# Performance work log

Hardware: AMD Instinct MI355X
Metric: run time of the kernel (lower is better)

## Reference

```python
"""One inference step (prompt group + sample group) of a hybrid autoregressive decoder.

Per layer (sandwich RMSNorm, parallel branches merged by learned sigmoid gates):
  u = RMSNorm(x)
  [ret q | ret k | ret v | ret gate | mla q-latent | mla kv-latent | mla rope key | mem q | 3 branch gates] = u @ w_in
  A = retention with per-head decay gamma_h = 1 - 2^(-5-h), chunkwise recurrent form, per-head RMS norm,
      swish output gate, then w_ret_o (to D_MODEL)
  B = multi-head latent attention: RMSNorm'd q / kv latents, per-head no-rope part from the latent,
      one shared rotary key, softmax over the causal past, then w_mla_o (to D_MODEL)
  C = cross-attention (4 heads) into 256 memory tokens, then w_x_o (to D_MODEL)
  h = x + RMSNorm((sig(gA)*A + sig(gB)*B + sig(gC)*C) @ w_out)
  y = h + RMSNorm(SwiGLU(RMSNorm(h)))

Inputs:
  x_prompt (BATCH, SEQ, D_MODEL), positions 0..SEQ-1
  x_sample (DEC_BATCH, DEC_SEQ, D_MODEL), positions PAST_LEN..PAST_LEN+DEC_SEQ-1
  mem_prompt (BATCH, N_MEM, D_MODEL)
  cache_ckv (DEPTH, N_POOL, PAGE_SIZE, MLA_KV_LORA)   paged normalised kv latents
  cache_kpe (DEPTH, N_POOL, PAGE_SIZE, MLA_D_ROPE)    paged rotary keys
  page_table (DEC_BATCH, PAST_LEN // PAGE_SIZE) int32
  state_ret (DEPTH, DEC_BATCH, RET_HEADS, RET_DK, RET_DV) retention state after position PAST_LEN-1
  cache_mem_k, cache_mem_v (DEPTH, DEC_BATCH, N_MEM, X_HEADS, X_HD)
  followed by the weights (leading DEPTH axis).

Returns the tuple:
  y_prompt          (BATCH, SEQ, D_MODEL)
  y_sample          (DEC_BATCH, DEC_SEQ, D_MODEL)
  new_ckv_prompt    (DEPTH, BATCH, SEQ, MLA_KV_LORA)
  new_kpe_prompt    (DEPTH, BATCH, SEQ, MLA_D_ROPE)
  new_ckv_sample    (DEPTH, DEC_BATCH, DEC_SEQ, MLA_KV_LORA)   rows for positions PAST_LEN..
  new_kpe_sample    (DEPTH, DEC_BATCH, DEC_SEQ, MLA_D_ROPE)
  new_ret_prompt    (DEPTH, BATCH, RET_HEADS, RET_DK, RET_DV)
  new_ret_sample    (DEPTH, DEC_BATCH, RET_HEADS, RET_DK, RET_DV)
  new_mem_k_prompt  (DEPTH, BATCH, N_MEM, X_HEADS, X_HD)
  new_mem_v_prompt  (DEPTH, BATCH, N_MEM, X_HEADS, X_HD)
"""
import functools
import jax, jax.numpy as jnp
from jax import lax

D_MODEL = 1024
BATCH = 8
SEQ = 2048
DEPTH = 1
DEC_BATCH = 128
DEC_SEQ = 4
PAST_LEN = 8192
PAGE_SIZE = 128

RET_HEADS = 4
RET_DK = 128
RET_DV = 256
RET_CHUNK = 128
MLA_HEADS = 8
MLA_Q_LORA = 384
MLA_KV_LORA = 256
MLA_D_NOPE = 128
MLA_D_ROPE = 64
MLA_D_V = 128
MLA_Q_BLOCK = 128
N_MEM = 256
X_HEADS = 4
X_HD = 64
N_BRANCH = 3
D_FF = -(-8 * D_MODEL // (3 * 256)) * 256
ROPE_BASE = 10000.0
RMS_EPS = 1e-6
IN_SIZES = (RET_HEADS * RET_DK, RET_HEADS * RET_DK, RET_HEADS * RET_DV, RET_HEADS * RET_DV,
            MLA_Q_LORA, MLA_KV_LORA, MLA_D_ROPE, X_HEADS * X_HD, N_BRANCH * D_MODEL)
D_IN = (2 * RET_HEADS * RET_DK + 2 * RET_HEADS * RET_DV + MLA_Q_LORA + MLA_KV_LORA
        + MLA_D_ROPE + X_HEADS * X_HD + N_BRANCH * D_MODEL)


def rms_norm(x, g):
    xf = x.astype(jnp.float32)
    y = xf * lax.rsqrt(jnp.mean(xf * xf, axis=-1, keepdims=True) + RMS_EPS)
    return (y * g.astype(jnp.float32)).astype(x.dtype)


def rope(x, pos):
    half = x.shape[-1] // 2
    inv = ROPE_BASE ** (-jnp.arange(half, dtype=jnp.float32) / half)
    ang = pos.astype(jnp.float32)[:, None] * inv[None, :]
    cos, sin = jnp.cos(ang)[:, None, :], jnp.sin(ang)[:, None, :]
    xf = x.astype(jnp.float32)
    x1, x2 = xf[..., :half], xf[..., half:]
    return jnp.concatenate([x1 * cos - x2 * sin, x1 * sin + x2 * cos], axis=-1).astype(x.dtype)


def split_cols(z):
    out, off = [], 0
    for n in IN_SIZES:
        out.append(z[..., off:off + n])
        off += n
    return out


def ret_log_gamma():
    return jnp.log1p(-jnp.exp2(-5.0 - jnp.arange(RET_HEADS, dtype=jnp.float32)))


def retention_chunk(q, k, v, s):
    L = q.shape[2]
    lg = ret_log_gamma()
    i = jnp.arange(L, dtype=jnp.float32)
    diff = i[:, None] - i[None, :]
    decay = jnp.where(diff[None] >= 0, jnp.exp(jnp.maximum(diff, 0.0)[None] * lg[:, None, None]), 0.0)
    q_dec = jnp.exp((i[None, :] + 1.0) * lg[:, None])
    k_dec = jnp.exp((L - 1.0 - i[None, :]) * lg[:, None])
    inner = jnp.einsum('bhid,bhjd->bhij', q, k) * decay
    o = (jnp.einsum('bhij,bhje->bhie', inner, v)
         + jnp.einsum('bhid,bhde->bhie', q * q_dec[None, :, :, None], s))
    s_new = (s * jnp.exp(L * lg)[None, :, None, None]
             + jnp.einsum('bhjd,bhje->bhde', k * k_dec[None, :, :, None], v))
    return o, s_new


def retention_prompt(q, k, v):
    b, S = q.shape[:2]
    nc = S // RET_CHUNK

    def to_chunks(t):
        return t.reshape(b, nc, RET_CHUNK, RET_HEADS, t.shape[-1]).transpose(1, 0, 3, 2, 4)

    def step(s, xs):
        qc, kc, vc = xs
        o, s = retention_chunk(qc, kc, vc, s)
        return s, o

    s0 = jnp.zeros((b, RET_HEADS, RET_DK, RET_DV), jnp.float32)
    s_fin, o = lax.scan(step, s0, (to_chunks(q), to_chunks(k), to_chunks(v)))
    o = o.transpose(1, 0, 3, 2, 4).reshape(b, S, RET_HEADS, RET_DV)
    return o, s_fin


def retention_sample(q, k, v, s0):
    tr = lambda t: t.transpose(0, 2, 1, 3)
    o, s = retention_chunk(tr(q), tr(k), tr(v), s0)
    return tr(o), s


def mla_prompt_attend(q_lat, q_pe, ckv, kpe):
    b, S = q_lat.shape[:2]
    nb = S // MLA_Q_BLOCK
    scale = (MLA_D_NOPE + MLA_D_ROPE) ** -0.5
    kpos = jnp.arange(S)

    def blk(xs):
        ql, qp, start = xs
        s = jnp.einsum('bqhl,bkl->bhqk', ql, ckv) + jnp.einsum('bqhr,bkr->bhqk', qp, kpe)
        qpos = start + jnp.arange(MLA_Q_BLOCK)
        mask = kpos[None, :] <= qpos[:, None]
        s = jnp.where(mask, s.astype(jnp.float32) * scale, -jnp.inf)
        p = jax.nn.softmax(s, axis=-1).astype(ckv.dtype)
        return jnp.einsum('bhqk,bkl->bqhl', p, ckv)

    def to_blocks(t):
        return t.reshape(b, nb, MLA_Q_BLOCK, *t.shape[2:]).swapaxes(0, 1)

    o = lax.map(blk, (to_blocks(q_lat), to_blocks(q_pe), jnp.arange(nb) * MLA_Q_BLOCK))
    return o.swapaxes(0, 1).reshape(b, S, MLA_HEADS, MLA_KV_LORA)


def mla_sample_attend(q_lat, q_pe, ckv_new, kpe_new, ckv_past, kpe_past):
    T = q_lat.shape[1]
    P = ckv_past.shape[1]
    scale = (MLA_D_NOPE + MLA_D_ROPE) ** -0.5
    s_past = (jnp.einsum('bqhl,bkl->bhqk', q_lat, ckv_past)
              + jnp.einsum('bqhr,bkr->bhqk', q_pe, kpe_past)).astype(jnp.float32) * scale
    s_new = (jnp.einsum('bqhl,bkl->bhqk', q_lat, ckv_new)
             + jnp.einsum('bqhr,bkr->bhqk', q_pe, kpe_new)).astype(jnp.float32) * scale
    causal = jnp.arange(T)[None, :] <= jnp.arange(T)[:, None]
    s_new = jnp.where(causal, s_new, -jnp.inf)
    p = jax.nn.softmax(jnp.concatenate([s_past, s_new], axis=-1), axis=-1)
    p_past = p[..., :P].astype(ckv_past.dtype)
    p_new = p[..., P:].astype(ckv_new.dtype)
    return (jnp.einsum('bhqk,bkl->bqhl', p_past, ckv_past)
            + jnp.einsum('bhqk,bkl->bqhl', p_new, ckv_new))


def mem_kv(mem, p):
    b, m, _ = mem.shape
    mn = rms_norm(mem, p['norm_mem'])
    k = (mn @ p['w_mem_k']).reshape(b, m, X_HEADS, X_HD)
    v = (mn @ p['w_mem_v']).reshape(b, m, X_HEADS, X_HD)
    return k, v


def mem_attend(q, mk, mv):
    s = jnp.einsum('bshd,bmhd->bhsm', q, mk).astype(jnp.float32) * (X_HD ** -0.5)
    p = jax.nn.softmax(s, axis=-1).astype(mv.dtype)
    return jnp.einsum('bhsm,bmhd->bshd', p, mv)


def decoder_layer(x, pos, mem_k, mem_v, p, ret_fn, mla_fn):
    b, s, _ = x.shape
    u = rms_norm(x, p['norm_mix_pre'])
    rq, rk, rv, rg, cq, ckv, kpe, xq, gates = split_cols(u @ p['w_in'])

    rq = rope(rq.reshape(b, s, RET_HEADS, RET_DK), pos).astype(jnp.float32)
    rk = rope(rk.reshape(b, s, RET_HEADS, RET_DK), pos).astype(jnp.float32) * (RET_DK ** -0.5)
    rv = rv.reshape(b, s, RET_HEADS, RET_DV).astype(jnp.float32)
    o_ret, ret_state = ret_fn(rq, rk, rv)
    o_ret = o_ret * lax.rsqrt(jnp.mean(o_ret * o_ret, axis=-1, keepdims=True) + RMS_EPS)
    o_ret = (jax.nn.silu(rg.astype(jnp.float32)) * o_ret.reshape(b, s, RET_HEADS * RET_DV)).astype(x.dtype)
    a_ret = o_ret @ p['w_ret_o']

    cq = rms_norm(cq, p['norm_q_lat'])
    q = (cq @ p['w_uq']).reshape(b, s, MLA_HEADS, MLA_D_NOPE + MLA_D_ROPE)
    q_nope, q_pe = q[..., :MLA_D_NOPE], rope(q[..., MLA_D_NOPE:], pos)
    q_lat = jnp.einsum('bshd,hld->bshl', q_nope, p['w_uk'])
    ckv = rms_norm(ckv, p['norm_kv_lat'])
    kpe = rope(kpe[:, :, None, :], pos)[:, :, 0, :]
    o_lat = mla_fn(q_lat, q_pe, ckv, kpe)
    o_mla = jnp.einsum('bshl,hld->bshd', o_lat, p['w_uv']).reshape(b, s, MLA_HEADS * MLA_D_V)
    a_mla = o_mla @ p['w_mla_o']

    o_x = mem_attend(xq.reshape(b, s, X_HEADS, X_HD), mem_k, mem_v).reshape(b, s, X_HEADS * X_HD)
    a_x = o_x @ p['w_x_o']

    g = jax.nn.sigmoid(gates.astype(jnp.float32)).reshape(b, s, N_BRANCH, D_MODEL)
    mixed = (g[:, :, 0] * a_ret + g[:, :, 1] * a_mla + g[:, :, 2] * a_x).astype(x.dtype)
    h = x + rms_norm(mixed @ p['w_out'], p['norm_mix_post'])
    f = rms_norm(h, p['norm_ffn_pre'])
    f = (jax.nn.silu(f @ p['w_ffn_gate']) * (f @ p['w_ffn_up'])) @ p['w_ffn_down']
    y = h + rms_norm(f, p['norm_ffn_post'])
    return y, ret_state, ckv, kpe


def setup_inputs(seed: int = 0) -> dict:
    key = jax.random.key(seed)
    ks = jax.random.split(key, 32)
    n_pages = PAST_LEN // PAGE_SIZE
    n_used = DEC_BATCH * n_pages
    n_pool = n_used + max(1, n_used // 4)

    def nrm(i, shape, scale=1.0):
        return jax.random.normal(ks[i], shape, jnp.float32) * scale

    def gain(i, n):
        return 1.0 + nrm(i, (DEPTH, n), 0.05)

    page_table = jax.random.permutation(ks[5], n_pool)[:n_used].reshape(DEC_BATCH, n_pages).astype(jnp.int32)
    return {
        'x_prompt': nrm(0, (BATCH, SEQ, D_MODEL)),
        'x_sample': nrm(1, (DEC_BATCH, DEC_SEQ, D_MODEL)),
        'mem_prompt': nrm(2, (BATCH, N_MEM, D_MODEL)),
        'cache_ckv': nrm(3, (DEPTH, n_pool, PAGE_SIZE, MLA_KV_LORA)),
        'cache_kpe': nrm(4, (DEPTH, n_pool, PAGE_SIZE, MLA_D_ROPE)),
        'page_table': page_table,
        'state_ret': nrm(6, (DEPTH, DEC_BATCH, RET_HEADS, RET_DK, RET_DV), 0.5),
        'cache_mem_k': nrm(7, (DEPTH, DEC_BATCH, N_MEM, X_HEADS, X_HD)),
        'cache_mem_v': nrm(8, (DEPTH, DEC_BATCH, N_MEM, X_HEADS, X_HD)),
        'norm_mix_pre': gain(9, D_MODEL),
        'norm_mix_post': gain(10, D_MODEL),
        'norm_ffn_pre': gain(11, D_MODEL),
        'norm_ffn_post': gain(12, D_MODEL),
        'norm_mem': gain(13, D_MODEL),
        'norm_q_lat': gain(14, MLA_Q_LORA),
        'norm_kv_lat': gain(15, MLA_KV_LORA),
        'w_in': nrm(16, (DEPTH, D_MODEL, D_IN), D_MODEL ** -0.5),
        'w_uq': nrm(17, (DEPTH, MLA_Q_LORA, MLA_HEADS * (MLA_D_NOPE + MLA_D_ROPE)), MLA_Q_LORA ** -0.5),
        'w_uk': nrm(18, (DEPTH, MLA_HEADS, MLA_KV_LORA, MLA_D_NOPE), MLA_KV_LORA ** -0.5),
        'w_uv': nrm(19, (DEPTH, MLA_HEADS, MLA_KV_LORA, MLA_D_V), MLA_KV_LORA ** -0.5),
        'w_mem_k': nrm(20, (DEPTH, D_MODEL, X_HEADS * X_HD), D_MODEL ** -0.5),
        'w_mem_v': nrm(21, (DEPTH, D_MODEL, X_HEADS * X_HD), D_MODEL ** -0.5),
        'w_ret_o': nrm(22, (DEPTH, RET_HEADS * RET_DV, D_MODEL), (RET_HEADS * RET_DV) ** -0.5),
        'w_mla_o': nrm(23, (DEPTH, MLA_HEADS * MLA_D_V, D_MODEL), (MLA_HEADS * MLA_D_V) ** -0.5),
        'w_x_o': nrm(24, (DEPTH, X_HEADS * X_HD, D_MODEL), (X_HEADS * X_HD) ** -0.5),
        'w_out': nrm(25, (DEPTH, D_MODEL, D_MODEL), D_MODEL ** -0.5),
        'w_ffn_gate': nrm(26, (DEPTH, D_MODEL, D_FF), D_MODEL ** -0.5),
        'w_ffn_up': nrm(27, (DEPTH, D_MODEL, D_FF), D_MODEL ** -0.5),
        'w_ffn_down': nrm(28, (DEPTH, D_FF, D_MODEL), D_FF ** -0.5),
    }


def reference(x_prompt, x_sample, mem_prompt, cache_ckv, cache_kpe, page_table, state_ret,
              cache_mem_k, cache_mem_v, norm_mix_pre, norm_mix_post, norm_ffn_pre, norm_ffn_post,
              norm_mem, norm_q_lat, norm_kv_lat, w_in, w_uq, w_uk, w_uv, w_mem_k, w_mem_v,
              w_ret_o, w_mla_o, w_x_o, w_out, w_ffn_gate, w_ffn_up, w_ffn_down):
    db = x_sample.shape[0]
    past_len = page_table.shape[1] * cache_ckv.shape[2]
    pos_p = jnp.arange(x_prompt.shape[1])
    pos_s = past_len + jnp.arange(x_sample.shape[1])

    y_prompt, y_sample = x_prompt, x_sample
    ckv_p_l, kpe_p_l, ckv_s_l, kpe_s_l = [], [], [], []
    ret_p_l, ret_s_l, mk_p_l, mv_p_l = [], [], [], []
    for l in range(DEPTH):
        p = dict(norm_mix_pre=norm_mix_pre[l], norm_mix_post=norm_mix_post[l],
                 norm_ffn_pre=norm_ffn_pre[l], norm_ffn_post=norm_ffn_post[l],
                 norm_mem=norm_mem[l], norm_q_lat=norm_q_lat[l], norm_kv_lat=norm_kv_lat[l],
                 w_in=w_in[l], w_uq=w_uq[l], w_uk=w_uk[l], w_uv=w_uv[l],
                 w_mem_k=w_mem_k[l], w_mem_v=w_mem_v[l], w_ret_o=w_ret_o[l],
                 w_mla_o=w_mla_o[l], w_x_o=w_x_o[l], w_out=w_out[l],
                 w_ffn_gate=w_ffn_gate[l], w_ffn_up=w_ffn_up[l], w_ffn_down=w_ffn_down[l])

        mk_p, mv_p = mem_kv(mem_prompt, p)
        y_prompt, ret_p, ckv_p, kpe_p = decoder_layer(
            y_prompt, pos_p, mk_p, mv_p, p, retention_prompt, mla_prompt_attend)

        ckv_past = cache_ckv[l][page_table].reshape(db, past_len, MLA_KV_LORA)
        kpe_past = cache_kpe[l][page_table].reshape(db, past_len, MLA_D_ROPE)
        ret_fn = functools.partial(retention_sample, s0=state_ret[l].astype(jnp.float32))
        mla_fn = functools.partial(mla_sample_attend, ckv_past=ckv_past, kpe_past=kpe_past)
        y_sample, ret_s, ckv_s, kpe_s = decoder_layer(
            y_sample, pos_s, cache_mem_k[l], cache_mem_v[l], p, ret_fn, mla_fn)

        ckv_p_l.append(ckv_p)
        kpe_p_l.append(kpe_p)
        ckv_s_l.append(ckv_s)
        kpe_s_l.append(kpe_s)
        ret_p_l.append(ret_p.astype(x_prompt.dtype))
        ret_s_l.append(ret_s.astype(state_ret.dtype))
        mk_p_l.append(mk_p)
        mv_p_l.append(mv_p)

    new_ckv_prompt = jnp.stack(ckv_p_l)
    new_kpe_prompt = jnp.stack(kpe_p_l)
    new_ckv_sample = jnp.stack(ckv_s_l)
    new_kpe_sample = jnp.stack(kpe_s_l)
    new_ret_prompt = jnp.stack(ret_p_l)
    new_ret_sample = jnp.stack(ret_s_l)
    new_mem_k_prompt = jnp.stack(mk_p_l)
    new_mem_v_prompt = jnp.stack(mv_p_l)
    return (y_prompt, y_sample, new_ckv_prompt, new_kpe_prompt, new_ckv_sample, new_kpe_sample,
            new_ret_prompt, new_ret_sample, new_mem_k_prompt, new_mem_v_prompt)
```

## Files before the change

kernel.hip:

```cpp
#include <hip/hip_runtime.h>
#include <cstdio>
#include <cstdint>

#ifndef PROBE_DUP
#define PROBE_DUP -1
#endif
#ifndef PROBE_SUB
#define PROBE_SUB 0xff
#endif
#ifndef MK_ONE_LAUNCH
#define MK_ONE_LAUNCH 1
#endif

#define LAS __attribute__((address_space(3)))
#define GAS __attribute__((address_space(1)))
#define DI __device__ __forceinline__
typedef float f32x4 __attribute__((ext_vector_type(4)));
typedef __bf16 bf16x2_t __attribute__((ext_vector_type(2)));
typedef float f32x2_t __attribute__((ext_vector_type(2)));
DI unsigned cvtpk(float lo, float hi) { f32x2_t v = {lo, hi}; bf16x2_t b = __builtin_convertvector(v, bf16x2_t); return __builtin_bit_cast(unsigned, b); }

namespace {
constexpr int DM = 1024, NB = 8, SEQ = 2048, NP = NB * SEQ, DB = 128, DS = 4, NS = DB * DS, NT = NP + NS;
constexpr int PAST = 8192, PAGE = 128, NPAGES = PAST / PAGE;
constexpr int RH = 4, RDK = 128, RDV = 256;
constexpr int MH = 8, QL = 384, KVL = 256, DNOPE = 128, DROPE = 64, DVH = 128, DQH = DNOPE + DROPE;
constexpr int NMEM = 256, XH = 4, XHD = 64;
constexpr int DFF = 2816, DIN = 7104, ZLD = 7168;
constexpr int C_RQ = 0, C_RK = 512, C_RV = 1024, C_RG = 2048, C_CQ = 3072, C_CKV = 3456, C_KPE = 3712, C_XQ = 3776, C_G = 4032;
constexpr float EPS = 1e-6f;
constexpr int NPOS = SEQ + DS;
constexpr int NTHREADS = 512, NWAVES = 8;
constexpr int LDS_BYTES = 147456;
constexpr int MISC_OFF = 147456 - 256;

constexpr size_t O_YP = 0, O_YS = O_YP + (size_t)NP * DM, O_CKVP = O_YS + (size_t)NS * DM, O_KPEP = O_CKVP + (size_t)NP * KVL,
                 O_CKVS = O_KPEP + (size_t)NP * DROPE, O_KPES = O_CKVS + (size_t)NS * KVL, O_RETP = O_KPES + (size_t)NS * DROPE,
                 O_RETS = O_RETP + (size_t)NB * RH * RDK * RDV, O_MKP = O_RETS + (size_t)DB * RH * RDK * RDV, O_MVP = O_MKP + (size_t)NB * NMEM * 256,
                 O_END = O_MVP + (size_t)NB * NMEM * 256;

constexpr size_t al256(size_t x) { return (x + 255) & ~(size_t)255; }
constexpr size_t WS_CTL = 0, CTL_BYTES = 1u << 20;
constexpr size_t WS_COSA = WS_CTL + CTL_BYTES;
constexpr size_t WS_SINA = WS_COSA + al256((size_t)NPOS * 64 * 4);
constexpr size_t WS_COSB = WS_SINA + al256((size_t)NPOS * 64 * 4);
constexpr size_t WS_SINB = WS_COSB + al256((size_t)NPOS * 32 * 4);
constexpr size_t WS_U = WS_SINB + al256((size_t)NPOS * 32 * 4);
constexpr size_t WS_MN = WS_U + (size_t)NT * DM * 4;
constexpr size_t WS_Z = WS_MN + (size_t)NB * NMEM * DM * 4;
constexpr size_t WS_RQ = WS_Z + (size_t)NT * ZLD * 4;
constexpr size_t WS_RK = WS_RQ + (size_t)NT * 512 * 4;
constexpr size_t WS_CQN = WS_RK + (size_t)NT * 512 * 4;
constexpr size_t WS_CKVN = WS_CQN + (size_t)NT * QL * 4;
constexpr size_t WS_KPER = WS_CKVN + (size_t)NT * KVL * 4;
constexpr size_t WS_Q = WS_KPER + (size_t)NT * DROPE * 4;
constexpr size_t WS_QLAT = WS_Q + (size_t)NT * 1536 * 4;
constexpr size_t WS_QPE = WS_QLAT + (size_t)NT * 2048 * 4;
constexpr size_t WS_ORET = WS_QPE + (size_t)NT * 512 * 4;
constexpr size_t WS_OLAT = WS_ORET + (size_t)NT * 1024 * 4;
constexpr size_t WS_OX = WS_OLAT + (size_t)NT * 2048 * 4;
constexpr size_t WS_OMLA = WS_OX + (size_t)NT * 256 * 4;
constexpr size_t WS_ORETN = WS_OMLA + (size_t)NT * 1024 * 4;
constexpr size_t WS_ARET = WS_ORETN + (size_t)NT * 1024 * 4;
constexpr size_t WS_AMLA = WS_ARET + (size_t)NT * 1024 * 4;
constexpr size_t WS_AX = WS_AMLA + (size_t)NT * 1024 * 4;
constexpr size_t WS_MIX = WS_AX + (size_t)NT * 1024 * 4;
constexpr size_t WS_HP = WS_MIX + (size_t)NT * 1024 * 4;
constexpr size_t WS_H = WS_HP + (size_t)NT * 1024 * 4;
constexpr size_t WS_F = WS_H + (size_t)NT * 1024 * 4;
constexpr size_t WS_GG = WS_F + (size_t)NT * 1024 * 4;
constexpr size_t WS_UP = WS_GG + (size_t)NT * DFF * 4;
constexpr size_t WS_ACT = WS_UP + (size_t)NT * DFF * 4;
constexpr size_t WS_FO = WS_ACT + (size_t)NT * DFF * 4;
constexpr size_t WS_F32_END = WS_FO + (size_t)NT * 1024 * 4;
constexpr size_t WS_WIN_T = al256(WS_F32_END);
constexpr size_t WS_WMKV_T = WS_WIN_T + (size_t)ZLD * 1024 * 2;
constexpr size_t WS_WUQ_T = WS_WMKV_T + (size_t)512 * 1024 * 2;
constexpr size_t WS_WRO_T = WS_WUQ_T + (size_t)1536 * 384 * 2;
constexpr size_t WS_WMO_T = WS_WRO_T + (size_t)1024 * 1024 * 2;
constexpr size_t WS_WXO_T = WS_WMO_T + (size_t)1024 * 1024 * 2;
constexpr size_t WS_WO_T = WS_WXO_T + (size_t)1024 * 256 * 2;
constexpr size_t WS_WGU_T = WS_WO_T + (size_t)1024 * 1024 * 2;
constexpr size_t WS_WD_T = WS_WGU_T + (size_t)5632 * 1024 * 2;
constexpr size_t WS_UB = WS_WD_T + (size_t)1024 * 2816 * 2;
constexpr size_t WS_MNB = WS_UB + (size_t)NT * 1024 * 2;
constexpr size_t WS_CQNB = WS_MNB + (size_t)2048 * 1024 * 2;
constexpr size_t WS_ORETNB = WS_CQNB + (size_t)NT * 384 * 2;
constexpr size_t WS_OMLAB = WS_ORETNB + (size_t)NT * 1024 * 2;
constexpr size_t WS_OXB = WS_OMLAB + (size_t)NT * 1024 * 2;
constexpr size_t WS_MIXB = WS_OXB + (size_t)NT * 256 * 2;
constexpr size_t WS_FB = WS_MIXB + (size_t)NT * 1024 * 2;
constexpr size_t WS_ACTB = WS_FB + (size_t)NT * 1024 * 2;
constexpr size_t WS_WUK_T = WS_ACTB + (size_t)NT * 2816 * 2;
constexpr size_t WS_WUV_T = WS_WUK_T + (size_t)1024 * 256 * 2;
constexpr size_t WS_CKVNB = WS_WUV_T + (size_t)1024 * 256 * 2;
constexpr size_t WS_KPERB = WS_CKVNB + (size_t)NT * 256 * 2;
constexpr size_t WS_XQB = WS_KPERB + (size_t)NT * 64 * 2;
constexpr size_t WS_MKB = WS_XQB + (size_t)NT * 256 * 2;
constexpr size_t WS_MVT = WS_MKB + (size_t)2048 * 256 * 2;
constexpr size_t WS_KN = WS_MVT + (size_t)2048 * 256 * 2;
constexpr size_t WS_VT = WS_KN + (size_t)NP * 1024 * 2;
constexpr size_t WS_QB = WS_VT + (size_t)NP * 1024 * 2;
constexpr size_t WS_RQT = WS_QB + (size_t)NT * 1536 * 2;
constexpr size_t WS_RKT = WS_RQT + (size_t)NP * 512 * 2;
constexpr size_t WS_RKTT = WS_RKT + (size_t)NP * 512 * 2;
constexpr size_t WS_RVT = WS_RKTT + (size_t)NP * 512 * 2;
constexpr size_t WS_UT = WS_RVT + (size_t)NT * 1024 * 2;
constexpr size_t WS_SPT = WS_UT + (size_t)512 * 32768 * 4;
constexpr size_t WS_QLATB = WS_SPT + (size_t)512 * 32768 * 2;
constexpr size_t WS_PO = WS_QLATB + (size_t)NS * 2048 * 2;
constexpr size_t WS_PML = WS_PO + (size_t)DB * 2 * 32 * 256 * 4;
constexpr size_t WS_PART = al256(WS_PML + (size_t)DB * 2 * 32 * 2 * 4);
constexpr size_t WS_QPEB_ = WS_PART + (size_t)11 * 512 * 1024 * 4;
constexpr size_t WS_QPEB = al256(WS_QPEB_ + 0 * WS_PML + (size_t)DB * 2 * 32 * 2 * 4);
constexpr size_t WS_SGB = WS_QPEB + (size_t)NT * 512 * 2;
constexpr size_t WS_SRGB = WS_SGB + (size_t)NT * 3072 * 2;
constexpr size_t WS_T0B = WS_SRGB + (size_t)NT * 1024 * 2;
constexpr size_t WS_T1B = WS_T0B + (size_t)NT * 1024 * 2;
constexpr size_t WS_WUKB = WS_T1B + (size_t)NT * 1024 * 2;
constexpr size_t WS_END = WS_WUKB + (size_t)8 * 256 * 128 * 2;

constexpr int CW_BAR = 4096;

#define XB_TMO      128
#define XB_XCNT(j)  (256  + 64 * (j))
#define XB_XSUB(j)  (1280 + 64 * (j))
#define XB_XGEN(j)  (2304 + 64 * (j))
#define XB_TOP      3328
#define XB_TOPGEN   3392
#define XCD_BAR_WORDS 3456
#define XB_SPIN_CAP (1u << 25)

DI unsigned xb_ld(unsigned* p)              { return __hip_atomic_load(p, __ATOMIC_RELAXED, __HIP_MEMORY_SCOPE_AGENT); }
DI unsigned xb_add(unsigned* p, unsigned v) { return __hip_atomic_fetch_add(p, v, __ATOMIC_RELAXED, __HIP_MEMORY_SCOPE_AGENT); }
DI unsigned xb_xcc_id() { return (unsigned)__builtin_amdgcn_s_getreg((3 << 11) | 20) & 0xFu; }
#define XB_SPIN(cond, bar) do { unsigned _sp = 0; while (cond) { __builtin_amdgcn_s_sleep(1); \
    if ((++_sp & 255u) == 0u) { if (xb_ld(&(bar)[XB_TMO])) break; if (_sp > XB_SPIN_CAP) { atomicAdd(&(bar)[XB_TMO], 1u); break; } } } } while (0)

struct XcdBarrier { unsigned* bar; unsigned x; volatile LAS unsigned* st; };

DI XcdBarrier xcd_barrier_post(unsigned* bar, volatile LAS unsigned* st) {
    XcdBarrier b; b.bar = bar; b.x = xb_xcc_id(); b.st = st;
    if (threadIdx.x == 0) (void)xb_add(&bar[XB_XCNT(b.x)], 1u);
    return b;
}
DI void xcd_barrier_complete(unsigned* bar, unsigned x, unsigned& nloc, unsigned& nx) {
    const unsigned G = gridDim.x * gridDim.y * gridDim.z;
    unsigned sum, cnt, mine, sp = 0u;
    for (;;) {
        sum = 0u; cnt = 0u; mine = 0u;
#pragma unroll
        for (unsigned j = 0; j < 16; ++j) { const unsigned c = xb_ld(&bar[XB_XCNT(j)]); sum += c; cnt += (c > 0u) ? 1u : 0u; mine = (j == x) ? c : mine; }
        if (sum == G) break;
        __builtin_amdgcn_s_sleep(1);
        if ((++sp & 255u) == 0u) { if (xb_ld(&bar[XB_TMO])) break; if (sp > XB_SPIN_CAP) { atomicAdd(&bar[XB_TMO], 1u); break; } }
    }
    nloc = mine > 0u ? mine : 1u; nx = cnt > 0u ? cnt : 1u;
}
DI void xcd_barrier(const XcdBarrier& b) {
    asm volatile("s_waitcnt vmcnt(0)" ::: "memory");
    __syncthreads();
    if (threadIdx.x == 0) {
        unsigned* bar = b.bar;
        __builtin_amdgcn_s_waitcnt(0);
        unsigned nloc = b.st[0], nx = b.st[1];
        if (nloc == 0u) { xcd_barrier_complete(bar, b.x, nloc, nx); b.st[0] = nloc; b.st[1] = nx; }
        const unsigned old = xb_add(&bar[XB_XSUB(b.x)], 1u);
        const unsigned gen = old / nloc;
        if (old + 1u == (gen + 1u) * nloc) {
            __builtin_amdgcn_fence(__ATOMIC_RELEASE, "agent");
            asm volatile("s_waitcnt vmcnt(0)" ::: "memory");
            const unsigned og = xb_add(&bar[XB_TOP], 1u);
            const unsigned tg = og / nx;
            if (og + 1u == (tg + 1u) * nx) xb_add(&bar[XB_TOPGEN], 1u);
            else XB_SPIN(xb_ld(&bar[XB_TOPGEN]) == tg, bar);
            __builtin_amdgcn_fence(__ATOMIC_ACQUIRE, "agent");
            xb_add(&bar[XB_XGEN(b.x)], 1u);
            asm volatile("s_waitcnt vmcnt(0)" ::: "memory");
        } else {
            XB_SPIN(xb_ld(&bar[XB_XGEN(b.x)]) == gen, bar);
            __builtin_amdgcn_fence(__ATOMIC_ACQUIRE, "agent");
            asm volatile("s_waitcnt vmcnt(0)" ::: "memory");
        }
    }
    __syncthreads();
}

DI float wave_sum(float v) {
#pragma unroll
    for (int o = 1; o < 64; o <<= 1) v += __shfl_xor(v, o);
    return v;
}
DI float wave_max(float v) {
#pragma unroll
    for (int o = 1; o < 64; o <<= 1) v = fmaxf(v, __shfl_xor(v, o));
    return v;
}
DI float sigmoidf_(float x) { return 1.f / (1.f + expf(-x)); }
DI float siluf_(float x) { return x / (1.f + expf(-x)); }
DI int pos_index(int row) { return row < NP ? (row & (SEQ - 1)) : SEQ + ((row - NP) & (DS - 1)); }
DI float lg_gamma(int h) { return h == 0 ? -0.03174869831458027f : h == 1 ? -0.015748356968139112f : h == 2 ? -0.007843177461025892f : -0.003913899321136329f; }


namespace pg8 {
typedef unsigned short bf16_t;
typedef short bf16x8 __attribute__((ext_vector_type(8)));
typedef unsigned u32x4 __attribute__((ext_vector_type(4)));
typedef unsigned u32x2 __attribute__((ext_vector_type(2)));
constexpr int BM = 256, BK = 64, HALF = 128, HTB = HALF * BK * 2, STAGE_BYTES = 8 * HTB, NXCD = 8, WGM = 8;
__host__ __device__ __forceinline__ int lds_byte(int r, int c) { const int st = (r >> 4) * 2 + (c >> 5), rr = r & 15, cc = c & 31, ob = rr * 64 + cc * 2; return st * 1024 + (ob ^ (((ob >> 9) & 1) << 5)); }
__host__ __device__ __forceinline__ void stage_rc(int b, int& R, int& C) { const int st = b / 1024, sb = b % 1024, swz = sb ^ (((sb >> 9) & 1) << 5); R = (st >> 1) * 16 + swz / 64; C = (st & 1) * 32 + (swz % 64) / 2; }
__host__ __device__ __forceinline__ int perm32(int rho) { const int n = rho >> 4, i = rho & 15; return 8 * (i >> 2) + 4 * n + (i & 3); }
struct Unit { int pm, pn, ks; };
struct Gemm { const bf16_t* A; const bf16_t* Bt; int M, N, K, lda, ldb, ksl; };
struct StaticOrder {
    int nM, nN, nwg, G, c;
    __host__ __device__ void init(int M, int N, int G_, int c_) { nM = M / BM; nN = N / BM; nwg = nM * nN; G = G_; c = c_; }
    __host__ __device__ bool next(int i, Unit& u) const {
        const long L = (long)i * G + c; if (L >= nwg) return false;
        int wgid = (int)L; { const int q = nwg / NXCD, r = nwg % NXCD, xcd = wgid % NXCD, off = wgid / NXCD; wgid = (xcd < r ? xcd * (q + 1) : r * (q + 1) + (xcd - r) * q) + off; }
        const int nig = WGM * nN, gid = wgid / nig, fm = gid * WGM, gsz = (nM - fm) < WGM ? (nM - fm) : WGM;
        u.pm = fm + ((wgid % nig) % gsz); u.pn = (wgid % nig) / gsz; u.ks = 0; return true;
    }
    __device__ __forceinline__ void a_ready(const Unit&) const {}
    __device__ __forceinline__ void done(const Unit&) const {}
};
__device__ __forceinline__ unsigned cvt_pk_bf16(float lo, float hi) { return cvtpk(lo, hi); }
struct SplitOrder {
    int KS, c;
    __host__ __device__ bool next(int i, Unit& u) const { if (i != 0 || c >= 8 * KS) return false; const int tile = c / KS; u.ks = c % KS; u.pm = 64 + (tile >> 2); u.pn = tile & 3; return true; }
    __device__ __forceinline__ void a_ready(const Unit&) const {}
    __device__ __forceinline__ void done(const Unit&) const {}
};
struct EpiPart {
    static constexpr bool PERM = false, AFTER_DRAIN = false;
    float* C;
    __device__ __forceinline__ void operator()(const f32x4 (&acc)[2][2][4][2], const Unit& u, int wr, int wc, int fr, int fq) const {
        const int row0 = (u.pm - 64) * BM + wr * 64 + fr, col0 = u.pn * BM + wc * 32 + 4 * fq; float* base = C + (size_t)u.ks * (512 * 1024);
#pragma unroll
        for (int ai = 0; ai < 2; ++ai)
#pragma unroll
            for (int m = 0; m < 4; ++m) { float* rowp = base + (size_t)(row0 + ai * HALF + m * 16) * 1024 + col0;
#pragma unroll
                for (int bj = 0; bj < 2; ++bj)
#pragma unroll
                    for (int n = 0; n < 2; ++n) *(f32x4*)(rowp + bj * HALF + n * 16) = acc[ai][bj][m][n]; }
    }
};
struct P1Order {
    StaticOrder so;
    __host__ __device__ void init(int G_, int c_) { so.init(64 * 256, 24 * 256, G_, c_); }
    __host__ __device__ bool next(int i, Unit& u) const {
        const long L = (long)i * so.G + so.c;
        if (L < 1536) { so.next(i, u); if (u.pn >= 4) u.pn += 4; return true; }
        u.ks = 0;
        if (L < 1536 + 56) { const int idx = (int)L - 1536; u.pm = 64 + idx / 28; u.pn = idx % 28; return true; }
        if (L < 1536 + 56 + 16) { const int idx = (int)L - 1592; u.pm = 66 + idx / 2; u.pn = 28 + idx % 2; return true; }
        return false;
    }
    __device__ __forceinline__ void a_ready(const Unit&) const {}
    __device__ __forceinline__ void done(const Unit&) const {}
};
struct EpiP1 {
    static constexpr bool PERM = true, AFTER_DRAIN = false;
    bf16_t* Zp; int ldz; float* mk; float* mv; bf16_t* srg; bf16_t* sg; int c_rg, c_g;
    __device__ __forceinline__ void operator()(const f32x4 (&acc)[2][2][4][2], const Unit& u, int wr, int wc, int fr, int fq) const {
        if (u.pm >= 66) {
            float* base = (u.pn == 28) ? mk : mv; const int row0 = (u.pm - 66) * BM + wr * 64 + fr, col0 = wc * 32 + 8 * fq;
#pragma unroll
            for (int ai = 0; ai < 2; ++ai)
#pragma unroll
                for (int m = 0; m < 4; ++m) { float* rowp = base + (size_t)(row0 + ai * HALF + m * 16) * 256 + col0;
#pragma unroll
                    for (int bj = 0; bj < 2; ++bj) { *(f32x4*)(rowp + bj * HALF) = acc[ai][bj][m][0]; *(f32x4*)(rowp + bj * HALF + 4) = acc[ai][bj][m][1]; } }
            return;
        }
        const int row0 = u.pm * BM + wr * 64 + fr, col0 = u.pn * BM + wc * 32 + 8 * fq;
#pragma unroll
        for (int bj = 0; bj < 2; ++bj) { const int c = col0 + bj * HALF;
            if (c >= c_g + 3072) continue;
            const int kind = c >= c_g ? 2 : (c >= c_rg && c < c_rg + 1024) ? 1 : 0;
            bf16_t* dst = kind == 2 ? sg + (c - c_g) : kind == 1 ? srg + (c - c_rg) : Zp + c; const int ld = kind == 2 ? 3072 : kind == 1 ? 1024 : ldz;
#pragma unroll
            for (int ai = 0; ai < 2; ++ai)
#pragma unroll
                for (int m = 0; m < 4; ++m) { f32x4 v0 = acc[ai][bj][m][0], v1 = acc[ai][bj][m][1];
                    if (kind) {
#pragma unroll
                        for (int e = 0; e < 4; ++e) { const float s0 = 1.f / (1.f + __expf(-v0[e])), s1 = 1.f / (1.f + __expf(-v1[e])); v0[e] = kind == 2 ? s0 : v0[e] * s0; v1[e] = kind == 2 ? s1 : v1[e] * s1; } }
                    u32x4 w; w.x = cvt_pk_bf16(v0[0], v0[1]); w.y = cvt_pk_bf16(v0[2], v0[3]); w.z = cvt_pk_bf16(v1[0], v1[1]); w.w = cvt_pk_bf16(v1[2], v1[3]);
                    *(u32x4*)(dst + (size_t)(row0 + ai * HALF + m * 16) * ld) = w; } }
    }
};
struct EpiF32S {
    static constexpr bool PERM = false, AFTER_DRAIN = false;
    float* C; int ldc; int split_tiles; size_t split_stride;
    __device__ __forceinline__ void operator()(const f32x4 (&acc)[2][2][4][2], const Unit& u, int wr, int wc, int fr, int fq) const {
        int pn = u.pn; float* base = C; if (split_tiles) { const int t = pn / split_tiles; base += (size_t)t * split_stride; pn -= t * split_tiles; }
        const int row0 = u.pm * BM + wr * 64 + fr, col0 = pn * BM + wc * 32 + 4 * fq;
#pragma unroll
        for (int ai = 0; ai < 2; ++ai)
#pragma unroll
            for (int m = 0; m < 4; ++m) { float* rowp = base + (size_t)(row0 + ai * HALF + m * 16) * ldc + col0;
#pragma unroll
                for (int bj = 0; bj < 2; ++bj)
#pragma unroll
                    for (int n = 0; n < 2; ++n) *(f32x4*)(rowp + bj * HALF + n * 16) = acc[ai][bj][m][n]; }
    }
};
struct EpiBf16S {
    static constexpr bool PERM = true, AFTER_DRAIN = false;
    bf16_t* O; int ldc;
    __device__ __forceinline__ void operator()(const f32x4 (&acc)[2][2][4][2], const Unit& u, int wr, int wc, int fr, int fq) const {
        const int row0 = u.pm * BM + wr * 64 + fr, col0 = u.pn * BM + wc * 32 + 8 * fq;
#pragma unroll
        for (int ai = 0; ai < 2; ++ai)
#pragma unroll
            for (int m = 0; m < 4; ++m) { bf16_t* rowp = O + (size_t)(row0 + ai * HALF + m * 16) * ldc + col0;
#pragma unroll
                for (int bj = 0; bj < 2; ++bj) { const f32x4 v0 = acc[ai][bj][m][0], v1 = acc[ai][bj][m][1];
                    u32x4 w; w.x = cvt_pk_bf16(v0[0], v0[1]); w.y = cvt_pk_bf16(v0[2], v0[3]); w.z = cvt_pk_bf16(v1[0], v1[1]); w.w = cvt_pk_bf16(v1[2], v1[3]);
                    *(u32x4*)(rowp + bj * HALF) = w; } }
    }
};
struct EpiSwiGLU {
    static constexpr bool PERM = true, AFTER_DRAIN = false;
    bf16_t* O; int ldc;
    __device__ __forceinline__ void operator()(const f32x4 (&acc)[2][2][4][2], const Unit& u, int wr, int wc, int fr, int fq) const {
        const int row0 = u.pm * BM + wr * 64 + fr, col0 = u.pn * (BM / 2) + wc * 16 + 4 * fq;
#pragma unroll
        for (int ai = 0; ai < 2; ++ai)
#pragma unroll
            for (int m = 0; m < 4; ++m) { bf16_t* rowp = O + (size_t)(row0 + ai * HALF + m * 16) * ldc + col0;
#pragma unroll
                for (int bj = 0; bj < 2; ++bj) { const f32x4 v0 = acc[ai][bj][m][0], v1 = acc[ai][bj][m][1];
                    const float a0 = v0[0] / (1.f + __expf(-v0[0])) * v0[1], a1 = v0[2] / (1.f + __expf(-v0[2])) * v0[3];
                    const float a2 = v1[0] / (1.f + __expf(-v1[0])) * v1[1], a3 = v1[2] / (1.f + __expf(-v1[2])) * v1[3];
                    u32x2 w; w.x = cvt_pk_bf16(a0, a1); w.y = cvt_pk_bf16(a2, a3);
                    *(u32x2*)(rowp + bj * (HALF / 2)) = w; } }
    }
};
template <int MODE  > struct EpiGate {
    static constexpr bool PERM = true, AFTER_DRAIN = false;
    const bf16_t* sg; const bf16_t* tin; bf16_t* tout; int ldc;
    __device__ __forceinline__ void operator()(const f32x4 (&acc)[2][2][4][2], const Unit& u, int wr, int wc, int fr, int fq) const {
        const int row0 = u.pm * BM + wr * 64 + fr, col0 = u.pn * BM + wc * 32 + 8 * fq;
#pragma unroll
        for (int ai = 0; ai < 2; ++ai)
#pragma unroll
            for (int m = 0; m < 4; ++m) { const size_t r = (size_t)(row0 + ai * HALF + m * 16);
#pragma unroll
                for (int bj = 0; bj < 2; ++bj) { const int c = col0 + bj * HALF;
                    const u32x4 gq = *(const u32x4*)(sg + r * 3072 + c); u32x4 tq = {0u, 0u, 0u, 0u}; if (MODE >= 1) tq = *(const u32x4*)(tin + r * ldc + c);
                    const f32x4 v0 = acc[ai][bj][m][0], v1 = acc[ai][bj][m][1]; u32x4 w;
#define EG_ONE(dst, x0, x1, gw_, tw_) { float a_ = (x0) * __builtin_bit_cast(float, (gw_) << 16), b_ = (x1) * __builtin_bit_cast(float, (gw_) & 0xffff0000u); \
                        if (MODE >= 1) { a_ += __builtin_bit_cast(float, (tw_) << 16); b_ += __builtin_bit_cast(float, (tw_) & 0xffff0000u); } dst = cvt_pk_bf16(a_, b_); }
                    EG_ONE(w.x, v0[0], v0[1], gq.x, tq.x) EG_ONE(w.y, v0[2], v0[3], gq.y, tq.y) EG_ONE(w.z, v1[0], v1[1], gq.z, tq.z) EG_ONE(w.w, v1[2], v1[3], gq.w, tq.w)
#undef EG_ONE
                    *(u32x4*)(tout + r * ldc + c) = w; } }
    }
};
template <class Epi, class Sched, bool ALIGN_EPI = false, bool SP2 = false>
__device__ __forceinline__ void gemm_phase(LAS unsigned char* lds, const Gemm g, const Sched& S, const Epi& E) {
    const int tid = threadIdx.x, wid = __builtin_amdgcn_readfirstlane(tid >> 6), lane = tid & 63, wr = wid >> 2, wc = wid & 3, fr = lane & 15, fq = lane >> 4;
    const int K = g.K, nt = K / BK;
    unsigned voffA[2], voffB[2];
#pragma unroll
    for (int i = 0; i < 2; ++i) { int R, C; stage_rc(tid * 16 + i * 8192, R, C); const int Rb = Epi::PERM ? ((R & ~31) + perm32(R & 31)) : R;
        voffA[i] = (unsigned)(R * g.lda + C) * 2u; voffB[i] = (unsigned)(Rb * g.ldb + C) * 2u; }
    const size_t kstep = (size_t)(BK * 2);
    const size_t hstepA = (size_t)HALF * g.lda * 2, hstepB = (size_t)HALF * g.ldb * 2;
    const size_t tstepA = 2 * hstepA, tstepB = 2 * hstepB;
    const unsigned ldsw = (unsigned)wid * 1024u;
    const int aoff = lds_byte(wr * 64 + fr, fq * 8), boff = lds_byte(wc * 32 + fr, fq * 8);
#define PG8_SA(b, h) (((b) * 2 + (h)) * HTB)
#define PG8_SB(b, h) ((4 + (b) * 2 + (h)) * HTB)
#define PG8_STAGE(bufoff, gbase, voff) do { _Pragma("unroll") for (int _i = 0; _i < 2; ++_i) \
        __builtin_amdgcn_global_load_lds((const unsigned*)((const char*)(gbase) + (voff)[_i]), (LAS unsigned*)(lds + (bufoff) + ldsw + _i * 8192), 16, 0, 0); } while (0)
#define PG8_LDA(dst, b, h) do { _Pragma("unroll") for (int m = 0; m < 4; ++m) _Pragma("unroll") for (int k = 0; k < 2; ++k) dst[m][k] = *(const LAS bf16x8*)(lds + PG8_SA(b, h) + aoff + m * 2048 + k * 1024); } while (0)
#define PG8_LDB(dst, b, h) do { _Pragma("unroll") for (int n = 0; n < 2; ++n) _Pragma("unroll") for (int k = 0; k < 2; ++k) dst[n][k] = *(const LAS bf16x8*)(lds + PG8_SB(b, h) + boff + n * 2048 + k * 1024); } while (0)
#define PG8_MMA(ai, bj, At, Bt) do { __builtin_amdgcn_s_setprio(1); _Pragma("unroll") for (int m = 0; m < 4; ++m) _Pragma("unroll") for (int n = 0; n < 2; ++n) _Pragma("unroll") for (int k = 0; k < 2; ++k) \
        acc[ai][bj][m][n] = __builtin_amdgcn_mfma_f32_16x16x32_bf16(Bt[n][k], At[m][k], acc[ai][bj][m][n], 0, 0, 0); __builtin_amdgcn_s_setprio(0); } while (0)
#define PG8_WAIT_V(n) asm volatile("s_waitcnt vmcnt(" #n ")" ::: "memory")
#define PG8_WAIT_L(n) asm volatile("s_waitcnt lgkmcnt(" #n ")" ::: "memory")
#define PG8_BAR __builtin_amdgcn_s_barrier()
#define PG8_SCHED __builtin_amdgcn_sched_barrier(0)
    Unit cur, nxt; int ui = 0;
    if (!S.next(0, cur)) return;
    f32x4 acc[2][2][4][2];
#pragma unroll
    for (int a = 0; a < 2; ++a)
#pragma unroll
        for (int b = 0; b < 2; ++b)
#pragma unroll
            for (int m = 0; m < 4; ++m)
#pragma unroll
                for (int n = 0; n < 2; ++n) acc[a][b][m][n] = (f32x4){0.f, 0.f, 0.f, 0.f};
    bf16x8 At[4][2], B0[2][2], B1[2][2];
    const size_t kslb = (size_t)g.ksl * 2;
    const char* cA = (const char*)g.A + (size_t)cur.pm * tstepA + cur.ks * kslb; const char* cB = (const char*)g.Bt + (size_t)cur.pn * tstepB + cur.ks * kslb;
    S.a_ready(cur);
    if constexpr (SP2) {
        PG8_STAGE(PG8_SB(0, 0), cB, voffB); PG8_STAGE(PG8_SB(0, 1), cB + hstepB, voffB); PG8_STAGE(PG8_SA(0, 0), cA, voffA); PG8_STAGE(PG8_SA(0, 1), cA + hstepA, voffA);
        if (wr == 1) PG8_BAR;
        PG8_WAIT_V(2); PG8_BAR;
        PG8_STAGE(PG8_SB(1, 0), cB + kstep, voffB); PG8_STAGE(PG8_SA(1, 0), cA + kstep, voffA); PG8_STAGE(PG8_SB(1, 1), cB + hstepB + kstep, voffB);
        PG8_WAIT_V(6); PG8_BAR;
    } else {
        PG8_STAGE(PG8_SB(0, 0), cB, voffB); PG8_STAGE(PG8_SA(0, 0), cA, voffA); PG8_STAGE(PG8_SB(0, 1), cB + hstepB, voffB); PG8_STAGE(PG8_SA(0, 1), cA + hstepA, voffA);
        if (wr == 1) PG8_BAR;
        PG8_WAIT_V(4); PG8_BAR;
        PG8_STAGE(PG8_SB(1, 0), cB + kstep, voffB); PG8_STAGE(PG8_SA(1, 0), cA + kstep, voffA); PG8_STAGE(PG8_SB(1, 1), cB + hstepB + kstep, voffB);
        PG8_WAIT_V(6); PG8_BAR;
    }
    for (;;) {
        const bool has_next = S.next(ui + 1, nxt);
        const char* nA = has_next ? (const char*)g.A + (size_t)nxt.pm * tstepA + nxt.ks * kslb : cA; const char* nB = has_next ? (const char*)g.Bt + (size_t)nxt.pn * tstepB + nxt.ks * kslb : cB;
#pragma unroll 1
        for (int t = 0; t < nt; t += 2) {
            const bool last = (t == nt - 2);
            const char* a1 = cA + (size_t)(t + 1) * kstep;
            const char* a2 = last ? nA : cA + (size_t)(t + 2) * kstep; const char* b2 = last ? nB : cB + (size_t)(t + 2) * kstep;
            const char* a3 = a2 + kstep; const char* b3 = b2 + kstep;
            if (last && has_next) S.a_ready(nxt);
            if constexpr (SP2) {
            PG8_LDB(B0, 0, 0); PG8_LDB(B1, 0, 1); PG8_SCHED; PG8_LDA(At, 0, 0); PG8_STAGE(PG8_SA(1, 1), a1 + hstepA, voffA);
            PG8_WAIT_V(8); PG8_WAIT_L(0); PG8_BAR; PG8_MMA(0, 0, At, B0); PG8_MMA(0, 1, At, B1); PG8_BAR; PG8_SCHED;
            PG8_LDA(At, 0, 1); PG8_STAGE(PG8_SB(0, 0), b2, voffB); PG8_STAGE(PG8_SB(0, 1), b2 + hstepB, voffB); PG8_STAGE(PG8_SA(0, 0), a2, voffA);
            PG8_WAIT_V(8); PG8_WAIT_L(0); PG8_BAR; PG8_MMA(1, 0, At, B0); PG8_MMA(1, 1, At, B1); PG8_BAR; PG8_SCHED;
            PG8_LDB(B0, 1, 0); PG8_LDB(B1, 1, 1); PG8_SCHED; PG8_LDA(At, 1, 0); PG8_STAGE(PG8_SA(0, 1), a2 + hstepA, voffA);
            PG8_WAIT_V(8); PG8_WAIT_L(0); PG8_BAR; PG8_MMA(0, 0, At, B0); PG8_MMA(0, 1, At, B1); PG8_BAR; PG8_SCHED;
            PG8_LDA(At, 1, 1); PG8_STAGE(PG8_SB(1, 0), b3, voffB); PG8_STAGE(PG8_SB(1, 1), b3 + hstepB, voffB); PG8_STAGE(PG8_SA(1, 0), a3, voffA);
            PG8_WAIT_V(8); PG8_WAIT_L(0); PG8_BAR; PG8_MMA(1, 0, At, B0); PG8_MMA(1, 1, At, B1); PG8_BAR; PG8_SCHED;
            } else {
            PG8_LDB(B0, 0, 0); PG8_SCHED; PG8_LDA(At, 0, 0); PG8_STAGE(PG8_SA(1, 1), a1 + hstepA, voffA);
            PG8_WAIT_L(8); PG8_BAR; PG8_WAIT_L(0); PG8_MMA(0, 0, At, B0); PG8_BAR; PG8_SCHED;
            PG8_LDB(B1, 0, 1); PG8_STAGE(PG8_SB(0, 0), b2, voffB);
            PG8_BAR; PG8_WAIT_L(0); PG8_MMA(0, 1, At, B1); PG8_BAR;
            PG8_LDA(At, 0, 1); PG8_STAGE(PG8_SA(0, 0), a2, voffA);
            PG8_BAR; PG8_WAIT_L(0); PG8_MMA(1, 0, At, B0); PG8_BAR; PG8_SCHED;
            PG8_STAGE(PG8_SB(0, 1), b2 + hstepB, voffB);
            PG8_WAIT_V(6); PG8_BAR; PG8_MMA(1, 1, At, B1); PG8_BAR;
            PG8_LDB(B0, 1, 0); PG8_SCHED; PG8_LDA(At, 1, 0); PG8_STAGE(PG8_SA(0, 1), a2 + hstepA, voffA);
            PG8_WAIT_L(8); PG8_BAR; PG8_WAIT_L(0); PG8_MMA(0, 0, At, B0); PG8_BAR; PG8_SCHED;
            PG8_LDB(B1, 1, 1); PG8_STAGE(PG8_SB(1, 0), b3, voffB);
            PG8_BAR; PG8_WAIT_L(0); PG8_MMA(0, 1, At, B1); PG8_BAR;
            PG8_LDA(At, 1, 1); PG8_STAGE(PG8_SA(1, 0), a3, voffA);
            PG8_BAR; PG8_WAIT_L(0); PG8_MMA(1, 0, At, B0); PG8_BAR; PG8_SCHED;
            PG8_STAGE(PG8_SB(1, 1), b3 + hstepB, voffB);
            PG8_WAIT_V(6); PG8_BAR; PG8_MMA(1, 1, At, B1); PG8_BAR;
            }
        }
        if constexpr (ALIGN_EPI) { if (wr == 0) PG8_BAR; }
        if constexpr (!Epi::AFTER_DRAIN) { E(acc, cur, wr, wc, fr, fq); S.done(cur); }
        if (!has_next) break;
#pragma unroll
        for (int a = 0; a < 2; ++a)
#pragma unroll
            for (int b = 0; b < 2; ++b)
#pragma unroll
                for (int m = 0; m < 4; ++m)
#pragma unroll
                    for (int n = 0; n < 2; ++n) acc[a][b][m][n] = (f32x4){0.f, 0.f, 0.f, 0.f};
        cur = nxt; cA = nA; cB = nB; ++ui;
        if constexpr (ALIGN_EPI) { if (wr == 1) PG8_BAR; }
    }
    PG8_WAIT_V(0);
    if constexpr (!ALIGN_EPI) { if (wr == 0) PG8_BAR; }
    PG8_BAR;
    if constexpr (Epi::AFTER_DRAIN) { E.fused(acc, cur, wr, wc, fr, fq, lds, wid, lane); S.done(cur); }
#undef PG8_SA
#undef PG8_SB
#undef PG8_STAGE
#undef PG8_LDA
#undef PG8_LDB
#undef PG8_MMA
#undef PG8_WAIT_V
#undef PG8_WAIT_L
#undef PG8_BAR
#undef PG8_SCHED
}
}
typedef unsigned short bf16_t;
DI unsigned pk2(float lo, float hi) { return pg8::cvt_pk_bf16(lo, hi); }
DI bf16_t f2bf(float f) { return (bf16_t)(pg8::cvt_pk_bf16(f, 0.f) & 0xffffu); }
DI void transpose_item(const float* W, int N, bf16_t* WT, int ldt, int row_off, int rmul, LAS float* scr, int item, int lane) {
    const int nblk = N / 32, kb = item / nblk, nb = item % nblk, k0 = 64 * kb, n0 = 32 * nb;
#pragma unroll 8
    for (int i = 0; i < 32; ++i) { const int kk = 2 * i + (lane >> 5); scr[kk * 33 + (lane & 31)] = W[(size_t)(k0 + kk) * N + n0 + (lane & 31)]; }
    asm volatile("s_waitcnt lgkmcnt(0)" ::: "memory");
    const int c = lane & 7;
#pragma unroll
    for (int j = 0; j < 4; ++j) { const int n = (lane >> 3) + 8 * j; const LAS float* sp = scr + (8 * c) * 33 + n;
        pg8::u32x4 o; o.x = pk2(sp[0 * 33], sp[1 * 33]); o.y = pk2(sp[2 * 33], sp[3 * 33]); o.z = pk2(sp[4 * 33], sp[5 * 33]); o.w = pk2(sp[6 * 33], sp[7 * 33]);
        *(pg8::u32x4*)(WT + (size_t)(row_off + rmul * (n0 + n)) * ldt + k0 + 8 * c) = o; }
    asm volatile("s_waitcnt lgkmcnt(0)" ::: "memory");
}
DI void transpose_w(const float* W, int K, int N, bf16_t* WT, int ldt, int row_off, LAS float* scr, int gw, int NGW, int lane, int& rot, int rmul = 1) {
    const int nitems = (K / 64) * (N / 32);
    int first = gw - (rot % NGW); if (first < 0) first += NGW;
    for (int it = first; it < nitems; it += NGW) transpose_item(W, N, WT, ldt, row_off, rmul, scr, it, lane);
    rot += nitems;
}

struct Args {
    const float* in[29]; float* out; unsigned char* ws; int ph_lo, ph_hi, sub, pad;
};

DI unsigned short f2bf_raw(float f) { unsigned u = __builtin_bit_cast(unsigned, f); return (unsigned short)((u + 0x7fffu + ((u >> 16) & 1u)) >> 16); }
DI void sgemm_naive(LAS float* lds, const float* __restrict__ A, int lda, const float* __restrict__ B, long sbk, long sbn,
                    float* __restrict__ C, int ldc, int M, int N, int K, int bid, int G, unsigned short* Cb = nullptr) {
    LAS float* As = lds;
    LAS float* Bs = lds + 16 * 132;
    const int tid = threadIdx.x, tx = tid & 15, ty = tid >> 4;
    const int ntn = N / 64, ntiles = (M / 128) * ntn;
    for (int t = bid; t < ntiles; t += G) {
        const int m0 = (t / ntn) * 128, n0 = (t % ntn) * 64;
        float acc[4][4];
#pragma unroll
        for (int i = 0; i < 4; ++i)
#pragma unroll
            for (int j = 0; j < 4; ++j) acc[i][j] = 0.f;
        for (int k0 = 0; k0 < K; k0 += 16) {
            {
                const int r = tid >> 2, kq = (tid & 3) * 4;
                const float4 v = *(const float4*)(A + (size_t)(m0 + r) * lda + k0 + kq);
                As[(kq + 0) * 132 + r] = v.x; As[(kq + 1) * 132 + r] = v.y; As[(kq + 2) * 132 + r] = v.z; As[(kq + 3) * 132 + r] = v.w;
            }
#pragma unroll
            for (int i = 0; i < 2; ++i) {
                const int idx = tid + i * 512, kk = idx >> 6, nn = idx & 63;
                Bs[kk * 64 + nn] = B[(size_t)(k0 + kk) * sbk + (size_t)(n0 + nn) * sbn];
            }
            __syncthreads();
#pragma unroll
            for (int kk = 0; kk < 16; ++kk) {
                const f32x4 a = *(const LAS f32x4*)(As + kk * 132 + ty * 4);
                const f32x4 b = *(const LAS f32x4*)(Bs + kk * 64 + tx * 4);
                const float av[4] = {a.x, a.y, a.z, a.w}, bv[4] = {b.x, b.y, b.z, b.w};
#pragma unroll
                for (int i = 0; i < 4; ++i)
#pragma unroll
                    for (int j = 0; j < 4; ++j) acc[i][j] += av[i] * bv[j];
            }
            __syncthreads();
        }
#pragma unroll
        for (int i = 0; i < 4; ++i) {
            float4 o; o.x = acc[i][0]; o.y = acc[i][1]; o.z = acc[i][2]; o.w = acc[i][3];
            if (Cb) { unsigned short* cb = Cb + (size_t)(m0 + ty * 4 + i) * ldc + n0 + tx * 4; cb[0] = f2bf_raw(o.x); cb[1] = f2bf_raw(o.y); cb[2] = f2bf_raw(o.z); cb[3] = f2bf_raw(o.w); }
            else *(float4*)(C + (size_t)(m0 + ty * 4 + i) * ldc + n0 + tx * 4) = o;
        }
    }
}

template <int DQK, int DV, bool V_IN_K, int MODE, class KV, class QF>
DI void attn_naive(LAS float* lds, const KV& kv, int nk_loop, const QF& qf, bool active, int limit, float scale, float lg, int tq, float* optr) {
    constexpr int KS = DQK + 1;
    constexpr int VS = V_IN_K ? KS : DV;
    LAS float* Ks = lds;
    LAS float* Vs = V_IN_K ? Ks : (lds + 64 * KS);
    LAS float* qs = lds + 64 * KS + (V_IN_K ? 0 : 64 * DV);
    LAS float* ps = qs + 8 * DQK;
    static_assert((64 * KS + (V_IN_K ? 0 : 64 * DV) + 8 * DQK + 8 * 64) * 4 <= MISC_OFF, "attn_naive LDS");
    const int tid = threadIdx.x, lane = tid & 63, w = tid >> 6;
    __syncthreads();
    for (int d = lane; d < DQK; d += 64) qs[w * DQK + d] = active ? qf(d) : 0.f;
    float m = -INFINITY, l = 0.f;
    float acc[DV / 64];
#pragma unroll
    for (int c = 0; c < DV / 64; ++c) acc[c] = 0.f;
    for (int base = 0; base < nk_loop; base += 64) {
        __syncthreads();
        for (int idx = tid; idx < 64 * DQK; idx += NTHREADS) { const int j = idx / DQK, d = idx - j * DQK, key = base + j; Ks[j * KS + d] = key < nk_loop ? kv.k(key, d) : 0.f; }
        if (!V_IN_K) for (int idx = tid; idx < 64 * DV; idx += NTHREADS) { const int j = idx / DV, e = idx - j * DV, key = base + j; Vs[j * DV + e] = key < nk_loop ? kv.v(key, e) : 0.f; }
        __syncthreads();
        const int key = base + lane; const bool valid = active && key <= limit && key < nk_loop;
        float s = 0.f;
        for (int d = 0; d < DQK; ++d) s += qs[w * DQK + d] * Ks[lane * KS + d];
        float p;
        if (MODE == 0) {
            s *= scale;
            const float cm = wave_max(valid ? s : -INFINITY);
            const float mn = fmaxf(m, cm);
            const float alpha = (mn == -INFINITY) ? 1.f : expf(m - mn);
            p = valid ? expf(s - mn) : 0.f;
            l = l * alpha + wave_sum(p);
#pragma unroll
            for (int c = 0; c < DV / 64; ++c) acc[c] *= alpha;
            m = mn;
        } else {
            p = valid ? s * expf((float)(tq - key) * lg) : 0.f;
        }
        ps[w * 64 + lane] = p;
        __syncthreads();
        for (int j = 0; j < 64; ++j) { const float pj = ps[w * 64 + j];
#pragma unroll
            for (int c = 0; c < DV / 64; ++c) acc[c] += pj * Vs[j * VS + lane + 64 * c]; }
    }
    if (active) {
#pragma unroll
        for (int c = 0; c < DV / 64; ++c) optr[lane + 64 * c] = (MODE == 0) ? acc[c] / l : acc[c];
    }
}

struct KvMlaPrompt { const float* ckvn; const float* kper; int b;
    DI float k(int key, int d) const { const size_t row = (size_t)b * SEQ + key; return d < KVL ? ckvn[row * KVL + d] : kper[row * DROPE + (d - KVL)]; }
    DI float v(int, int) const { return 0.f; } };
struct KvMlaSample { const float* ckvn; const float* kper; const float* cckv; const float* ckpe; const int* pt; int b;
    DI float k(int key, int d) const {
        if (key < PAST) { const size_t r = (size_t)pt[b * NPAGES + (key >> 7)] * PAGE + (key & (PAGE - 1)); return d < KVL ? cckv[r * KVL + d] : ckpe[r * DROPE + (d - KVL)]; }
        const size_t row = (size_t)NP + b * DS + (key - PAST); return d < KVL ? ckvn[row * KVL + d] : kper[row * DROPE + (d - KVL)]; }
    DI float v(int, int) const { return 0.f; } };
struct KvRet { const float* rk; const float* z; int b, h;
    DI float k(int key, int d) const { return rk[((size_t)b * SEQ + key) * 512 + h * RDK + d]; }
    DI float v(int key, int e) const { return z[((size_t)b * SEQ + key) * ZLD + C_RV + h * RDV + e]; } };
struct KvMem { const float* mk; const float* mv; int b, h;
    DI float k(int key, int d) const { return mk[(((size_t)b * NMEM + key) * XH + h) * XHD + d]; }
    DI float v(int key, int e) const { return mv[(((size_t)b * NMEM + key) * XH + h) * XHD + e]; } };


typedef float f32x16 __attribute__((ext_vector_type(16)));
typedef short bf16x8 __attribute__((ext_vector_type(8)));
typedef short s16x4 __attribute__((ext_vector_type(4)));
typedef unsigned u32x4_t __attribute__((ext_vector_type(4)));
typedef unsigned u32x2_t __attribute__((ext_vector_type(2)));
DI int crow(int i, int h) { return (i & 3) + 8 * (i >> 2) + 4 * h; }
#define MFMA32(a, b, c) __builtin_amdgcn_mfma_f32_32x32x16_bf16((a), (b), (c), 0, 0, 0)
template <int DQK, int DV, bool CAUSAL, class Src>
DI void flash_unit(LAS unsigned char* lds, const Src& src, int qpos0, int ntiles, bf16_t* O, int ldo, float c2) {
    constexpr int KP = DQK + 8, VP = 68, KS = DQK / 16, NBLK = DV / 32;
    constexpr int KBYTES = 64 * KP * 2, VBYTES = DV * VP * 2, BUF = KBYTES + VBYTES;
    constexpr int D8 = DQK / 8, NPK = (64 * D8) / NTHREADS, NPV = (DV * 8) / NTHREADS;
    static_assert((64 * D8) % NTHREADS == 0 && (DV * 8) % NTHREADS == 0 && 2 * BUF <= 131072, "flash_unit geometry");
    const int tid = threadIdx.x, lane = tid & 63, w = __builtin_amdgcn_readfirstlane(tid >> 6), l31 = lane & 31, h = lane >> 5;
    bf16x8 qf[KS];
#pragma unroll
    for (int s_ = 0; s_ < KS; ++s_) qf[s_] = src.qfrag(32 * w + l31, s_, h);
    f32x16 o[NBLK];
#pragma unroll
    for (int b = 0; b < NBLK; ++b)
#pragma unroll
        for (int i = 0; i < 16; ++i) o[b][i] = 0.f;
    float m = -INFINITY, lsum = 0.f;
    u32x4_t kreg[NPK], vreg[NPV];
#define FL_LOAD(t_) do { _Pragma("unroll") for (int i_ = 0; i_ < NPK; ++i_) { const int p_ = tid + i_ * NTHREADS; kreg[i_] = src.kpiece(64 * (t_) + p_ / D8, p_ % D8); } \
                         _Pragma("unroll") for (int i_ = 0; i_ < NPV; ++i_) { const int p_ = tid + i_ * NTHREADS; vreg[i_] = src.vpiece(p_ >> 3, 64 * (t_) + 8 * (p_ & 7)); } } while (0)
#define FL_STORE(buf_) do { _Pragma("unroll") for (int i_ = 0; i_ < NPK; ++i_) { const int p_ = tid + i_ * NTHREADS; *(LAS u32x4_t*)(lds + (buf_) * BUF + ((p_ / D8) * KP + (p_ % D8) * 8) * 2) = kreg[i_]; } \
                          _Pragma("unroll") for (int i_ = 0; i_ < NPV; ++i_) { const int p_ = tid + i_ * NTHREADS; LAS unsigned char* a_ = lds + (buf_) * BUF + KBYTES + ((p_ >> 3) * VP + (p_ & 7) * 8) * 2; \
                              *(LAS u32x2_t*)a_ = (u32x2_t){vreg[i_].x, vreg[i_].y}; *(LAS u32x2_t*)(a_ + 8) = (u32x2_t){vreg[i_].z, vreg[i_].w}; } } while (0)
    __syncthreads();
    FL_LOAD(0); FL_STORE(0);
    __syncthreads();
    const int qmine = qpos0 + 32 * w + l31, qlast = qpos0 + 32 * w + 31;
    for (int t = 0; t < ntiles; ++t) {
        const int buf = t & 1;
        if (t + 1 < ntiles) FL_LOAD(t + 1);
        if (!CAUSAL || 64 * t <= qlast) {
            const LAS unsigned char* kb_ = lds + buf * BUF; const LAS unsigned char* vb_ = kb_ + KBYTES;
            f32x16 st[2];
#pragma unroll
            for (int kb = 0; kb < 2; ++kb) {
#pragma unroll
                for (int i = 0; i < 16; ++i) st[kb][i] = 0.f;
#pragma unroll
                for (int g_ = 0; g_ < KS / 4; ++g_) { bf16x8 kf[4];
#pragma unroll
                    for (int j = 0; j < 4; ++j) kf[j] = *(const LAS bf16x8*)(kb_ + ((32 * kb + l31) * KP + 16 * (4 * g_ + j) + 8 * h) * 2);
#pragma unroll
                    for (int j = 0; j < 4; ++j) st[kb] = MFMA32(kf[j], qf[4 * g_ + j], st[kb]);
                    __builtin_amdgcn_sched_barrier(0); }
            }
            if (CAUSAL && 64 * t + 63 > qpos0 + 32 * w) {
#pragma unroll
                for (int kb = 0; kb < 2; ++kb)
#pragma unroll
                    for (int i = 0; i < 16; ++i) { const int key = 64 * t + 32 * kb + crow(i, h); st[kb][i] = key <= qmine ? st[kb][i] : -INFINITY; }
            }
            float mx = -INFINITY;
#pragma unroll
            for (int kb = 0; kb < 2; ++kb)
#pragma unroll
                for (int i = 0; i < 16; ++i) mx = fmaxf(mx, st[kb][i]);
            mx = fmaxf(mx, __shfl_xor(mx, 32));
            const float mn = fmaxf(m, mx);
            { const float alpha = __builtin_amdgcn_exp2f((m - mn) * c2);
                lsum *= alpha;
#pragma unroll
                for (int b = 0; b < NBLK; ++b)
#pragma unroll
                    for (int i = 0; i < 16; ++i) o[b][i] *= alpha;
                m = mn;
            }
            const float nmc = -mn * c2;
            float ps = 0.f;
#pragma unroll
            for (int kb = 0; kb < 2; ++kb)
#pragma unroll
                for (int i = 0; i < 16; ++i) { const float p = __builtin_amdgcn_exp2f(__builtin_fmaf(st[kb][i], c2, nmc)); st[kb][i] = p; ps += p; }
            lsum += ps;
            bf16x8 pf[4];
#pragma unroll
            for (int ks = 0; ks < 4; ++ks) { const int kb = ks >> 1, s2 = ks & 1; u32x4_t pk;
                pk.x = cvtpk(st[kb][8 * s2 + 0], st[kb][8 * s2 + 1]); pk.y = cvtpk(st[kb][8 * s2 + 2], st[kb][8 * s2 + 3]);
                pk.z = cvtpk(st[kb][8 * s2 + 4], st[kb][8 * s2 + 5]); pk.w = cvtpk(st[kb][8 * s2 + 6], st[kb][8 * s2 + 7]); pf[ks] = __builtin_bit_cast(bf16x8, pk); }
            __builtin_amdgcn_sched_barrier(0);
#pragma unroll
            for (int b = 0; b < NBLK; ++b) { bf16x8 vf[4];
#pragma unroll
                for (int ks = 0; ks < 4; ++ks) { const LAS unsigned char* a_ = vb_ + ((32 * b + l31) * VP + 16 * ks + 4 * h) * 2;
                    const s16x4 lo = *(const LAS s16x4*)a_, hi = *(const LAS s16x4*)(a_ + 16);
                    vf[ks] = __builtin_shufflevector(lo, hi, 0, 1, 2, 3, 4, 5, 6, 7); }
#pragma unroll
                for (int ks = 0; ks < 4; ++ks) o[b] = MFMA32(vf[ks], pf[ks], o[b]);
                __builtin_amdgcn_sched_barrier(0); }
        }
        if (t + 1 < ntiles) FL_STORE(buf ^ 1);
        __syncthreads();
    }
#undef FL_LOAD
#undef FL_STORE
    lsum += __shfl_xor(lsum, 32);
    const float inv = 1.f / lsum;
    bf16_t* orow = O + (size_t)(32 * w + l31) * ldo;
#pragma unroll
    for (int b = 0; b < NBLK; ++b)
#pragma unroll
        for (int g = 0; g < 4; ++g) { u32x2_t pk; pk.x = cvtpk(o[b][4 * g + 0] * inv, o[b][4 * g + 1] * inv); pk.y = cvtpk(o[b][4 * g + 2] * inv, o[b][4 * g + 3] * inv);
            *(u32x2_t*)(orow + 32 * b + 8 * g + 4 * h) = pk; }
}
struct SrcMlaP { const bf16_t* kn; const bf16_t* kpe; const bf16_t* vt; const bf16_t* qraw; const bf16_t* qpe; int b, hh; size_t row0;
    DI bf16x8 qfrag(int r, int s_, int h8) const { return s_ < 8 ? *(const bf16x8*)(qraw + (row0 + r) * 1536 + hh * DQH + 16 * s_ + 8 * h8) : *(const bf16x8*)(qpe + (row0 + r) * 512 + hh * DROPE + 16 * (s_ - 8) + 8 * h8); }
    DI u32x4_t kpiece(int key, int d8) const { const size_t row = (size_t)b * SEQ + key;
        return d8 < 16 ? *(const u32x4_t*)(kn + row * 1024 + hh * DNOPE + d8 * 8) : *(const u32x4_t*)(kpe + row * DROPE + (d8 - 16) * 8); }
    DI u32x4_t vpiece(int dv, int key0) const { return *(const u32x4_t*)(vt + (size_t)(hh * DVH + dv) * NP + (size_t)b * SEQ + key0); } };
struct SrcMemP { const bf16_t* mk; const bf16_t* mvt; const bf16_t* xq; int b, hh; size_t row0;
    DI bf16x8 qfrag(int r, int s_, int h8) const { return *(const bf16x8*)(xq + (row0 + r) * ZLD + hh * XHD + 16 * s_ + 8 * h8); }
    DI u32x4_t kpiece(int key, int d8) const { return *(const u32x4_t*)(mk + ((size_t)b * NMEM + key) * 256 + hh * XHD + d8 * 8); }
    DI u32x4_t vpiece(int dv, int key0) const { return *(const u32x4_t*)(mvt + (size_t)(hh * XHD + dv) * (NB * NMEM) + (size_t)b * NMEM + key0); } };


DI void ret_chunk_state(const bf16_t* __restrict__ RVT, const bf16_t* __restrict__ RKtT, float* __restrict__ UT, int b, int h, int c) {
    const int tid = threadIdx.x, lane = tid & 63, w = __builtin_amdgcn_readfirstlane(tid >> 6), l31 = lane & 31, hh = lane >> 5;
    const size_t tok0 = (size_t)b * SEQ + c * 128;
    f32x16 acc[4];
#pragma unroll
    for (int kb = 0; kb < 4; ++kb)
#pragma unroll
        for (int i = 0; i < 16; ++i) acc[kb][i] = 0.f;
    const bf16_t* ap = RVT + (size_t)(h * RDV + 32 * w + l31) * NT + tok0 + 8 * hh;
    const bf16_t* bp = RKtT + (size_t)(h * RDK + l31) * NP + tok0 + 8 * hh;
#pragma unroll
    for (int s_ = 0; s_ < 8; ++s_) { const bf16x8 a = *(const bf16x8*)(ap + 16 * s_);
#pragma unroll
        for (int kb = 0; kb < 4; ++kb) { const bf16x8 bfr = *(const bf16x8*)(bp + (size_t)(32 * kb) * NP + 16 * s_); acc[kb] = MFMA32(a, bfr, acc[kb]); } }
    float* u = UT + (size_t)(((b * RH + h) * 16) + c) * 32768;
#pragma unroll
    for (int kb = 0; kb < 4; ++kb)
#pragma unroll
        for (int i = 0; i < 16; ++i) u[(32 * w + crow(i, hh)) * RDK + 32 * kb + l31] = acc[kb][i];
}
DI void ret_chunk_out(const bf16_t* __restrict__ RQt, const bf16_t* __restrict__ RKt, const bf16_t* __restrict__ RVT, const bf16_t* __restrict__ SPT, float* __restrict__ ORET, int b, int h, int c) {
    const int tid = threadIdx.x, lane = tid & 63, w = __builtin_amdgcn_readfirstlane(tid >> 6), l31 = lane & 31, hh = lane >> 5;
    const int ib = w & 3, vh = w >> 2;
    const size_t tok0 = (size_t)b * SEQ + c * 128;
    bf16x8 qf[8];
    { const bf16_t* qp = RQt + (tok0 + 32 * ib + l31) * 512 + h * RDK + 8 * hh;
#pragma unroll
      for (int s_ = 0; s_ < 8; ++s_) qf[s_] = *(const bf16x8*)(qp + 16 * s_); }
    f32x16 o[4];
#pragma unroll
    for (int blk = 0; blk < 4; ++blk)
#pragma unroll
        for (int i = 0; i < 16; ++i) o[blk][i] = 0.f;
    const bf16_t* vbase = RVT + (size_t)(h * RDV + 32 * (4 * vh) + l31) * NT + tok0 + 4 * hh;
#pragma unroll 1
    for (int jb = 0; jb <= ib; ++jb) {
        f32x16 x;
#pragma unroll
        for (int i = 0; i < 16; ++i) x[i] = 0.f;
        const bf16_t* kp = RKt + (tok0 + 32 * jb + l31) * 512 + h * RDK + 8 * hh;
#pragma unroll
        for (int s_ = 0; s_ < 8; ++s_) { const bf16x8 kf = *(const bf16x8*)(kp + 16 * s_); x = MFMA32(kf, qf[s_], x); }
        if (jb == ib) {
#pragma unroll
            for (int i = 0; i < 16; ++i) x[i] = (crow(i, hh) <= l31) ? x[i] : 0.f;
        }
#pragma unroll
        for (int s2 = 0; s2 < 2; ++s2) {
            u32x4_t pk; pk.x = cvtpk(x[8 * s2 + 0], x[8 * s2 + 1]); pk.y = cvtpk(x[8 * s2 + 2], x[8 * s2 + 3]); pk.z = cvtpk(x[8 * s2 + 4], x[8 * s2 + 5]); pk.w = cvtpk(x[8 * s2 + 6], x[8 * s2 + 7]);
            const bf16x8 pa = __builtin_bit_cast(bf16x8, pk);
#pragma unroll
            for (int blk = 0; blk < 4; ++blk) { const bf16_t* vp = vbase + (size_t)(32 * blk) * NT + 32 * jb + 16 * s2;
                const s16x4 lo = *(const s16x4*)vp, hi = *(const s16x4*)(vp + 8);
                const bf16x8 vf = __builtin_shufflevector(lo, hi, 0, 1, 2, 3, 4, 5, 6, 7);
                o[blk] = MFMA32(pa, vf, o[blk]); }
        }
    }
    const bf16_t* sp = SPT + (size_t)(((b * RH + h) * 16) + c) * 32768 + (size_t)(32 * (4 * vh) + l31) * RDK + 8 * hh;
#pragma unroll
    for (int s_ = 0; s_ < 8; ++s_)
#pragma unroll
        for (int blk = 0; blk < 4; ++blk) { const bf16x8 sf = *(const bf16x8*)(sp + (size_t)(32 * blk) * RDK + 16 * s_); o[blk] = MFMA32(qf[s_], sf, o[blk]); }
#pragma unroll
    for (int blk = 0; blk < 4; ++blk)
#pragma unroll
        for (int i = 0; i < 16; ++i) ORET[(tok0 + 32 * ib + crow(i, hh)) * 1024 + h * RDV + 32 * (4 * vh + blk) + l31] = o[blk][i];
}


typedef short v4i16_t __attribute__((ext_vector_type(4)));
DI s16x4 vtr(const LAS unsigned char* p) { return __builtin_bit_cast(s16x4, __builtin_amdgcn_ds_read_tr16_b64_v4i16((LAS v4i16_t*)p)); }
constexpr int MS_NSPLIT = 2, MS_KEYS = PAST / MS_NSPLIT, MS_TILES = MS_KEYS / 64;
DI void mla_sample_unit(LAS unsigned char* lds, const float* __restrict__ cckv, const float* __restrict__ ckpe, const int* __restrict__ pt,
                        const bf16_t* __restrict__ QLATb, const bf16_t* __restrict__ QPEb, float* __restrict__ PO, float* __restrict__ PML, int b, int split, float c2) {
    constexpr int KP = 328, KBYTES = 64 * KP * 2, SP = 68;
    LAS float* Sc = (LAS float*)(lds + 2 * KBYTES);
    const int tid = threadIdx.x, lane = tid & 63, w = __builtin_amdgcn_readfirstlane(tid >> 6), l31 = lane & 31, hh = lane >> 5, l15 = lane & 15, g4 = lane >> 4;
    const int kg = w >> 1, qg = w & 1;
    bf16x8 qf[10];
    { const int qi = 16 * qg + l15, t = qi >> 3, head = qi & 7;
      const bf16_t* ql = QLATb + (size_t)(b * DS + t) * 2048 + head * KVL + 8 * g4;
      const bf16_t* qp = QPEb + (size_t)(NP + b * DS + t) * 512 + head * DROPE + 8 * g4;
#pragma unroll
      for (int s_ = 0; s_ < 8; ++s_) qf[s_] = *(const bf16x8*)(ql + 32 * s_);
#pragma unroll
      for (int s_ = 0; s_ < 2; ++s_) qf[8 + s_] = *(const bf16x8*)(qp + 32 * s_); }
    f32x16 o;
#pragma unroll
    for (int i = 0; i < 16; ++i) o[i] = 0.f;
    float m = -INFINITY, lsum = 0.f;
    f32x4 crA[8], prA[2], crB[8], prB[2];
    const unsigned voffc = (unsigned)(((tid >> 6) * KVL + 4 * (tid & 63)) * 4), voffp = (unsigned)(((tid >> 4) * DROPE + 4 * (tid & 15)) * 4);
#define MS_LOAD(t_, CR_, PR_) do { const int key0_ = split * MS_KEYS + 64 * (t_); const int pg_ = __builtin_amdgcn_readfirstlane(pt[b * NPAGES + (key0_ >> 7)]); \
        const size_t rowb_ = (size_t)pg_ * PAGE + (key0_ & (PAGE - 1)); const char* cb_ = (const char*)(cckv + rowb_ * KVL); const char* pb_ = (const char*)(ckpe + rowb_ * DROPE); \
        _Pragma("unroll") for (int i_ = 0; i_ < 8; ++i_) CR_[i_] = __builtin_nontemporal_load((const f32x4*)(cb_ + (size_t)i_ * (8 * KVL * 4) + voffc)); \
        _Pragma("unroll") for (int i_ = 0; i_ < 2; ++i_) PR_[i_] = __builtin_nontemporal_load((const f32x4*)(pb_ + (size_t)i_ * (32 * DROPE * 4) + voffp)); } while (0)
#define MS_STORE(buf_, CR_, PR_) do { \
        _Pragma("unroll") for (int i_ = 0; i_ < 8; ++i_) { const int pc_ = tid + i_ * NTHREADS; *(LAS u32x2_t*)(lds + (buf_) * KBYTES + ((pc_ >> 6) * KP + 4 * (pc_ & 63)) * 2) = (u32x2_t){cvtpk(CR_[i_][0], CR_[i_][1]), cvtpk(CR_[i_][2], CR_[i_][3])}; } \
        _Pragma("unroll") for (int i_ = 0; i_ < 2; ++i_) { const int pc_ = tid + i_ * NTHREADS; *(LAS u32x2_t*)(lds + (buf_) * KBYTES + ((pc_ >> 4) * KP + KVL + 4 * (pc_ & 15)) * 2) = (u32x2_t){cvtpk(PR_[i_][0], PR_[i_][1]), cvtpk(PR_[i_][2], PR_[i_][3])}; } } while (0)
    __syncthreads();
    MS_LOAD(0, crA, prA); MS_LOAD(1, crB, prB); MS_STORE(0, crA, prA); MS_LOAD(2, crA, prA);
    __syncthreads();
    const int q4 = (lane & 15) >> 2, p4 = lane & 3, blk = (lane >> 4) & 1;
    auto tile = [&](const int buf) __attribute__((always_inline)) {
        const LAS unsigned char* kb_ = lds + buf * KBYTES;
        {   f32x4 s4 = {0.f, 0.f, 0.f, 0.f};
            const LAS unsigned char* kr_ = kb_ + ((16 * kg + l15) * KP + 8 * g4) * 2;
#pragma unroll
            for (int g_ = 0; g_ < 2; ++g_) { bf16x8 kf[5];
#pragma unroll
                for (int j = 0; j < 5; ++j) kf[j] = *(const LAS bf16x8*)(kr_ + 64 * (5 * g_ + j));
#pragma unroll
                for (int j = 0; j < 5; ++j) s4 = __builtin_amdgcn_mfma_f32_16x16x32_bf16(kf[j], qf[5 * g_ + j], s4, 0, 0, 0); }
            *(LAS f32x4*)(Sc + (16 * qg + l15) * SP + 16 * kg + 4 * g4) = s4; }
        __syncthreads();
        f32x4 sv[8];
#pragma unroll
        for (int i = 0; i < 8; ++i) sv[i] = *(const LAS f32x4*)(Sc + l31 * SP + 8 * i + 4 * hh);
        float mx = -INFINITY;
#pragma unroll
        for (int i = 0; i < 8; ++i) mx = fmaxf(mx, fmaxf(fmaxf(sv[i][0], sv[i][1]), fmaxf(sv[i][2], sv[i][3])));
        mx = fmaxf(mx, __shfl_xor(mx, 32));
        const float mn = fmaxf(m, mx);
        if (__builtin_amdgcn_ballot_w64(mn > m) != 0ull) {
            const float alpha = __builtin_amdgcn_exp2f((m - mn) * c2);
            lsum *= alpha;
#pragma unroll
            for (int i = 0; i < 16; ++i) o[i] *= alpha;
            m = mn;
        }
        const float nmc = -mn * c2;
        float ps = 0.f;
#pragma unroll
        for (int i = 0; i < 8; ++i)
#pragma unroll
            for (int e = 0; e < 4; ++e) { const float p = __builtin_amdgcn_exp2f(__builtin_fmaf(sv[i][e], c2, nmc)); sv[i][e] = p; ps += p; }
        lsum += ps;
#pragma unroll
        for (int ks = 0; ks < 4; ++ks) { const LAS unsigned char* a_ = kb_ + ((16 * ks + 4 * hh + q4) * KP + 32 * w + 16 * blk + 4 * p4) * 2;
            const s16x4 lo = vtr(a_), hi = vtr(a_ + 8 * KP * 2);
            const bf16x8 vf = __builtin_shufflevector(lo, hi, 0, 1, 2, 3, 4, 5, 6, 7); u32x4_t pk;
            pk.x = cvtpk(sv[2 * ks][0], sv[2 * ks][1]); pk.y = cvtpk(sv[2 * ks][2], sv[2 * ks][3]);
            pk.z = cvtpk(sv[2 * ks + 1][0], sv[2 * ks + 1][1]); pk.w = cvtpk(sv[2 * ks + 1][2], sv[2 * ks + 1][3]);
            o = MFMA32(vf, __builtin_bit_cast(bf16x8, pk), o); }
    };
    static_assert(MS_TILES % 2 == 0 && MS_TILES >= 4 && 2 * KBYTES + 32 * SP * 4 <= MISC_OFF, "mla_sample_unit pipeline");
#pragma unroll 1
    for (int t = 0; t < MS_TILES; t += 2) {
        tile(0);
        MS_STORE(1, crB, prB);
        if (t + 3 < MS_TILES) MS_LOAD(t + 3, crB, prB);
        __syncthreads();
        tile(1);
        if (t + 2 < MS_TILES) { MS_STORE(0, crA, prA); }
        if (t + 4 < MS_TILES) MS_LOAD(t + 4, crA, prA);
        __syncthreads();
    }
#undef MS_LOAD
#undef MS_STORE
    lsum += __shfl_xor(lsum, 32);
    const int item = b * MS_NSPLIT + split;
    if (w == 0 && lane < 32) { PML[(item * 32 + lane) * 2] = m * c2; PML[(item * 32 + lane) * 2 + 1] = lsum; }
#pragma unroll
    for (int i = 0; i < 16; ++i) PO[((size_t)item * 32 + l31) * KVL + 32 * w + crow(i, hh)] = o[i];
}


struct RetItem { int b, h, c, vh; };
DI RetItem ret_item(int it) { RetItem r; r.vh = it & 1; r.c = (it >> 1) & 15; r.h = (it >> 5) & 3; r.b = it >> 7; return r; }
DI void ret_out_phase(LAS unsigned char* lds, const bf16_t* __restrict__ RQt, const bf16_t* __restrict__ RKt, const bf16_t* __restrict__ RVT, const bf16_t* __restrict__ SPT, float* __restrict__ ORET, int bid, int G) {
    constexpr int PITCH = 136, TILE = 128 * PITCH * 2;
    const int tid = threadIdx.x, lane = tid & 63, w = __builtin_amdgcn_readfirstlane(tid >> 6), l31 = lane & 31, hh = lane >> 5;
    const int ib = w & 3, dq = w >> 2;
    u32x4_t st[12];
#define RO_LOAD(it_) do { const RetItem q_ = ret_item(it_); const size_t tok0_ = (size_t)q_.b * SEQ + q_.c * 128; \
        _Pragma("unroll") for (int i_ = 0; i_ < 12; ++i_) { const int p_ = tid + i_ * NTHREADS, tl_ = p_ >> 11, row_ = (p_ >> 4) & 127, c16_ = p_ & 15; const bf16_t* src_; \
            if (tl_ == 0) src_ = RKt + (tok0_ + row_) * 512 + q_.h * RDK + 8 * c16_; \
            else if (tl_ == 1) src_ = RVT + (size_t)(q_.h * RDV + 128 * q_.vh + row_) * NT + tok0_ + 8 * c16_; \
            else src_ = SPT + (size_t)(((q_.b * RH + q_.h) * 16) + q_.c) * 32768 + (size_t)(128 * q_.vh + row_) * RDK + 8 * c16_; \
            st[i_] = *(const u32x4_t*)src_; } } while (0)
#define RO_STORE() do { _Pragma("unroll") for (int i_ = 0; i_ < 12; ++i_) { const int p_ = tid + i_ * NTHREADS, tl_ = p_ >> 11, row_ = (p_ >> 4) & 127, c16_ = p_ & 15; \
            *(LAS u32x4_t*)(lds + tl_ * TILE + (row_ * PITCH + 8 * c16_) * 2) = st[i_]; } } while (0)
    int it = bid;
    if (it < NB * RH * 16 * 2) RO_LOAD(it);
    for (; it < NB * RH * 16 * 2; it += G) {
        const RetItem q = ret_item(it); const size_t tok0 = (size_t)q.b * SEQ + q.c * 128;
        __syncthreads();
        RO_STORE();
        bf16x8 qf[8];
        { const bf16_t* qp = RQt + (tok0 + 32 * ib + l31) * 512 + q.h * RDK + 8 * hh;
#pragma unroll
          for (int s_ = 0; s_ < 8; ++s_) qf[s_] = *(const bf16x8*)(qp + 16 * s_); }
        __syncthreads();
        if (it + G < NB * RH * 16 * 2) RO_LOAD(it + G);
        const LAS unsigned char* Kl = lds; const LAS unsigned char* Vl = lds + TILE; const LAS unsigned char* Sl = lds + 2 * TILE;
        f32x16 o[2];
#pragma unroll
        for (int blk = 0; blk < 2; ++blk)
#pragma unroll
            for (int i = 0; i < 16; ++i) o[blk][i] = 0.f;
#pragma unroll 1
        for (int jb = 0; jb <= ib; ++jb) {
            f32x16 x;
#pragma unroll
            for (int i = 0; i < 16; ++i) x[i] = 0.f;
#pragma unroll
            for (int s_ = 0; s_ < 8; ++s_) { const bf16x8 kf = *(const LAS bf16x8*)(Kl + ((32 * jb + l31) * PITCH + 16 * s_ + 8 * hh) * 2); x = MFMA32(kf, qf[s_], x); }
            if (jb == ib) {
#pragma unroll
                for (int i = 0; i < 16; ++i) x[i] = (crow(i, hh) <= l31) ? x[i] : 0.f;
            }
#pragma unroll
            for (int s2 = 0; s2 < 2; ++s2) {
                u32x4_t pk; pk.x = cvtpk(x[8 * s2 + 0], x[8 * s2 + 1]); pk.y = cvtpk(x[8 * s2 + 2], x[8 * s2 + 3]); pk.z = cvtpk(x[8 * s2 + 4], x[8 * s2 + 5]); pk.w = cvtpk(x[8 * s2 + 6], x[8 * s2 + 7]);
                const bf16x8 pa = __builtin_bit_cast(bf16x8, pk);
#pragma unroll
                for (int blk = 0; blk < 2; ++blk) { const LAS unsigned char* vp = Vl + ((64 * dq + 32 * blk + l31) * PITCH + 32 * jb + 16 * s2 + 4 * hh) * 2;
                    const s16x4 lo = *(const LAS s16x4*)vp, hi = *(const LAS s16x4*)(vp + 16);
                    o[blk] = MFMA32(pa, __builtin_shufflevector(lo, hi, 0, 1, 2, 3, 4, 5, 6, 7), o[blk]); }
            }
        }
#pragma unroll
        for (int s_ = 0; s_ < 8; ++s_)
#pragma unroll
            for (int blk = 0; blk < 2; ++blk) { const bf16x8 sf = *(const LAS bf16x8*)(Sl + ((64 * dq + 32 * blk + l31) * PITCH + 16 * s_ + 8 * hh) * 2); o[blk] = MFMA32(qf[s_], sf, o[blk]); }
#pragma unroll
        for (int blk = 0; blk < 2; ++blk)
#pragma unroll
            for (int i = 0; i < 16; ++i) ORET[(tok0 + 32 * ib + crow(i, hh)) * 1024 + q.h * RDV + 128 * q.vh + 64 * dq + 32 * blk + l31] = o[blk][i];
    }
#undef RO_LOAD
#undef RO_STORE
}


DI void ret_state_phase(LAS unsigned char* lds, const bf16_t* __restrict__ RVT, const bf16_t* __restrict__ RKtT, float* __restrict__ UT, int bid, int G) {
    constexpr int PITCH = 136;
    const int tid = threadIdx.x, lane = tid & 63, w = __builtin_amdgcn_readfirstlane(tid >> 6), l31 = lane & 31, hh = lane >> 5;
    u32x4_t st[12];
#define RS_LOAD(it_) do { const int c_ = (it_) & 15, h_ = ((it_) >> 4) & 3, b_ = (it_) >> 6; const size_t tok0_ = (size_t)b_ * SEQ + c_ * 128; \
        _Pragma("unroll") for (int i_ = 0; i_ < 12; ++i_) { const int p_ = tid + i_ * NTHREADS, row_ = p_ >> 4, c16_ = p_ & 15; \
            const bf16_t* src_ = row_ < 256 ? RVT + (size_t)(h_ * RDV + row_) * NT + tok0_ + 8 * c16_ : RKtT + (size_t)(h_ * RDK + (row_ - 256)) * NP + tok0_ + 8 * c16_; \
            st[i_] = *(const u32x4_t*)src_; } } while (0)
    int it = bid;
    if (it < NB * RH * 16) RS_LOAD(it);
    for (; it < NB * RH * 16; it += G) {
        __syncthreads();
#pragma unroll
        for (int i = 0; i < 12; ++i) { const int p = tid + i * NTHREADS; *(LAS u32x4_t*)(lds + ((p >> 4) * PITCH + 8 * (p & 15)) * 2) = st[i]; }
        __syncthreads();
        if (it + G < NB * RH * 16) RS_LOAD(it + G);
        f32x16 acc[4];
#pragma unroll
        for (int kb = 0; kb < 4; ++kb)
#pragma unroll
            for (int i = 0; i < 16; ++i) acc[kb][i] = 0.f;
#pragma unroll
        for (int s_ = 0; s_ < 8; ++s_) { const bf16x8 a = *(const LAS bf16x8*)(lds + ((32 * w + l31) * PITCH + 16 * s_ + 8 * hh) * 2);
#pragma unroll
            for (int kb = 0; kb < 4; ++kb) { const bf16x8 b_ = *(const LAS bf16x8*)(lds + ((256 + 32 * kb + l31) * PITCH + 16 * s_ + 8 * hh) * 2); acc[kb] = MFMA32(a, b_, acc[kb]); } }
        float* u = UT + (size_t)it * 32768;
#pragma unroll
        for (int kb = 0; kb < 4; ++kb)
#pragma unroll
            for (int i = 0; i < 16; ++i) u[(32 * w + crow(i, hh)) * RDK + 32 * kb + l31] = acc[kb][i];
    }
#undef RS_LOAD
}

struct QPtr { const float* p; DI float operator()(int d) const { return p[d]; } };
struct QMla { const float* ql; const float* qp; DI float operator()(int d) const { return d < KVL ? ql[d] : qp[d - KVL]; } };
DI void rms_row(const float* x, const float* g, float* o, int n, int lane) {
    float s = 0.f;
    for (int i = lane; i < n; i += 64) { const float v = x[i]; s += v * v; }
    const float r = rsqrtf(wave_sum(s) / (float)n + EPS);
    for (int i = lane; i < n; i += 64) o[i] = x[i] * r * g[i];
}

DI void rms_row_bf16(const float* x, const float* g, bf16_t* o, int n, int lane) {
    float s = 0.f;
    for (int i = lane; i < n; i += 64) { const float v = x[i]; s += v * v; }
    const float r = rsqrtf(wave_sum(s) / (float)n + EPS);
    for (int i = lane; i < n; i += 64) o[i] = f2bf(x[i] * r * g[i]);
}
#define GEMM_PHASE(EPI, ...) pg8::gemm_phase<EPI, pg8::StaticOrder, true, true>(__VA_ARGS__)
#define GEMM_SPLIT(...) pg8::gemm_phase<pg8::EpiPart, pg8::SplitOrder, true, true>(__VA_ARGS__)
__global__ void __launch_bounds__(NTHREADS, 2) fwd_kernel(Args args) {
    extern __shared__ __attribute__((aligned(16))) unsigned char lds_raw[];
    LAS unsigned char* ldsb = (LAS unsigned char*)lds_raw;
    LAS float* lds = (LAS float*)ldsb;
    volatile LAS unsigned* MISC = (volatile LAS unsigned*)(ldsb + MISC_OFF);
    const int tid = threadIdx.x, lane = tid & 63, wave = tid >> 6;
    const int G = gridDim.x, bid = blockIdx.x;
    const int gw = bid * NWAVES + wave, NGW = G * NWAVES;
    unsigned char* ws = args.ws;
    float* out = args.out;
    const int lo = args.ph_lo, hi = args.ph_hi;

    if (tid < 64) MISC[tid] = 0u;
    __syncthreads();
    XcdBarrier bar; bar.bar = (unsigned*)(ws + WS_CTL) + CW_BAR; bar.x = 0; bar.st = MISC;
    if (hi - lo > 1) bar = xcd_barrier_post((unsigned*)(ws + WS_CTL) + CW_BAR, MISC);
#define IN(k) (lo <= (k) && (k) < hi)
#define SEAM(k) do { if (IN(k) && IN((k) + 1)) xcd_barrier(bar); } while (0)

#define x_prompt ((const float*)(args.in[0]))
#define x_sample ((const float*)(args.in[1]))
#define mem_prompt ((const float*)(args.in[2]))
#define cache_ckv ((const float*)(args.in[3]))
#define cache_kpe ((const float*)(args.in[4]))
#define page_table ((const int*)args.in[5])
#define state_ret ((const float*)(args.in[6]))
#define cache_mem_k ((const float*)(args.in[7]))
#define cache_mem_v ((const float*)(args.in[8]))
#define g_mix_pre ((const float*)(args.in[9]))
#define g_mix_post ((const float*)(args.in[10]))
#define g_ffn_pre ((const float*)(args.in[11]))
#define g_ffn_post ((const float*)(args.in[12]))
#define g_mem ((const float*)(args.in[13]))
#define g_qlat ((const float*)(args.in[14]))
#define g_kvlat ((const float*)(args.in[15]))
#define w_in ((const float*)(args.in[16]))
#define w_uq ((const float*)(args.in[17]))
#define w_uk ((const float*)(args.in[18]))
#define w_uv ((const float*)(args.in[19]))
#define w_mem_k ((const float*)(args.in[20]))
#define w_mem_v ((const float*)(args.in[21]))
#define w_ret_o ((const float*)(args.in[22]))
#define w_mla_o ((const float*)(args.in[23]))
#define w_x_o ((const float*)(args.in[24]))
#define w_out ((const float*)(args.in[25]))
#define w_gate ((const float*)(args.in[26]))
#define w_up ((const float*)(args.in[27]))
#define w_down ((const float*)(args.in[28]))
#define COSA ((float*)(ws + WS_COSA))
#define SINA ((float*)(ws + WS_SINA))
#define COSB ((float*)(ws + WS_COSB))
#define SINB ((float*)(ws + WS_SINB))
#define U ((float*)(ws + WS_U))
#define MN ((float*)(ws + WS_MN))
#define Zb ((bf16_t*)(ws + WS_Z))
#define RQ ((float*)(ws + WS_RQ))
#define RK ((float*)(ws + WS_RK))
#define CQN ((float*)(ws + WS_CQN))
#define CKVN ((float*)(ws + WS_CKVN))
#define KPER ((float*)(ws + WS_KPER))
#define Q ((float*)(ws + WS_Q))
#define QLAT ((float*)(ws + WS_QLAT))
#define QPE ((float*)(ws + WS_QPE))
#define ORET ((float*)(ws + WS_ORET))
#define OLAT ((float*)(ws + WS_OLAT))
#define OX ((float*)(ws + WS_OX))
#define OMLA ((float*)(ws + WS_OMLA))
#define ORETN ((float*)(ws + WS_ORETN))
#define ARET ((float*)(ws + WS_ARET))
#define AMLA ((float*)(ws + WS_AMLA))
#define AX ((float*)(ws + WS_AX))
#define MIX ((float*)(ws + WS_MIX))
#define HP ((float*)(ws + WS_HP))
#define H ((float*)(ws + WS_H))
#define F ((float*)(ws + WS_F))
#define GU ((float*)(ws + WS_GG))
#define FO ((float*)(ws + WS_FO))
#define WinT ((bf16_t*)(ws + WS_WIN_T))
#define WmkvT ((bf16_t*)(ws + WS_WMKV_T))
#define WuqT ((bf16_t*)(ws + WS_WUQ_T))
#define WroT ((bf16_t*)(ws + WS_WRO_T))
#define WmoT ((bf16_t*)(ws + WS_WMO_T))
#define WxoT ((bf16_t*)(ws + WS_WXO_T))
#define WoT ((bf16_t*)(ws + WS_WO_T))
#define WguT ((bf16_t*)(ws + WS_WGU_T))
#define WdT ((bf16_t*)(ws + WS_WD_T))
#define Ub ((bf16_t*)(ws + WS_UB))
#define MNb ((bf16_t*)(ws + WS_MNB))
#define CQNb ((bf16_t*)(ws + WS_CQNB))
#define ORETNb ((bf16_t*)(ws + WS_ORETNB))
#define OMLAb ((bf16_t*)(ws + WS_OMLAB))
#define OXb ((bf16_t*)(ws + WS_OXB))
#define MIXb ((bf16_t*)(ws + WS_MIXB))
#define Fb ((bf16_t*)(ws + WS_FB))
#define ACTb ((bf16_t*)(ws + WS_ACTB))
#define WukT ((bf16_t*)(ws + WS_WUK_T))
#define WuvT ((bf16_t*)(ws + WS_WUV_T))
#define CKVNb ((bf16_t*)(ws + WS_CKVNB))
#define KPERb ((bf16_t*)(ws + WS_KPERB))
#define XQb ((bf16_t*)(ws + WS_XQB))
#define MKb ((bf16_t*)(ws + WS_MKB))
#define MVT ((bf16_t*)(ws + WS_MVT))
#define KN ((bf16_t*)(ws + WS_KN))
#define VT ((bf16_t*)(ws + WS_VT))
#define Qb ((bf16_t*)(ws + WS_QB))
#define RQt ((bf16_t*)(ws + WS_RQT))
#define RKt ((bf16_t*)(ws + WS_RKT))
#define RKtT ((bf16_t*)(ws + WS_RKTT))
#define RVT ((bf16_t*)(ws + WS_RVT))
#define UT ((float*)(ws + WS_UT))
#define SPT ((bf16_t*)(ws + WS_SPT))
#define QPEb ((bf16_t*)(ws + WS_QPEB))
#define WukB ((bf16_t*)(ws + WS_WUKB))
#define PART ((float*)(ws + WS_PART))
#define SGb ((bf16_t*)(ws + WS_SGB))
#define SRGb ((bf16_t*)(ws + WS_SRGB))
#define T0b ((bf16_t*)(ws + WS_T0B))
#define T1b ((bf16_t*)(ws + WS_T1B))
#define QLATb ((bf16_t*)(ws + WS_QLATB))
#define PO ((float*)(ws + WS_PO))
#define PML ((float*)(ws + WS_PML))
    if (IN(0)) {
        for (int i = bid * NTHREADS + tid; i < NPOS * 64 + NPOS * 32; i += G * NTHREADS) {
            const bool a = i < NPOS * 64; const int j = a ? i : i - NPOS * 64; const int half = a ? 64 : 32;
            const int p = j / half, f = j % half; const int pos = p < SEQ ? p : PAST + (p - SEQ);
            const float inv = powf(10000.0f, -(float)f / (float)half);
            const float ang = (float)pos * inv;
            double rev = (double)ang * 0.15915494309189535; rev -= floor(rev);
            const float r = (float)rev;
            const float sn = __builtin_amdgcn_sinf(r), cs = __builtin_amdgcn_cosf(r);
            if (a) { COSA[j] = cs; SINA[j] = sn; } else { COSB[j] = cs; SINB[j] = sn; }
        }
#pragma unroll 1
        for (int pass = 0; pass < 2; ++pass) {
            const int nrows = pass ? NB * NMEM : NT; const float* gsrc = pass ? g_mem : g_mix_pre; bf16_t* dst = pass ? MNb : Ub;
            f32x4 a[4];
#define P0_SRC(r_) (pass ? mem_prompt + (size_t)(r_) * DM : (r_) < NP ? x_prompt + (size_t)(r_) * DM : x_sample + (size_t)((r_) - NP) * DM)
#define P0_LOAD(r_, A_) do { const float* s_ = P0_SRC(r_); _Pragma("unroll") for (int j_ = 0; j_ < 4; ++j_) A_[j_] = *(const f32x4*)(s_ + 4 * lane + 256 * j_); } while (0)
            int row = gw;
            if (row < nrows) P0_LOAD(row, a);
#pragma unroll 1
            for (; row < nrows; row += NGW) {
                f32x4 an[4]; const int nr = row + NGW;
                if (nr < nrows) P0_LOAD(nr, an);
                float ss = 0.f;
#pragma unroll
                for (int j = 0; j < 4; ++j) ss += a[j][0] * a[j][0] + a[j][1] * a[j][1] + a[j][2] * a[j][2] + a[j][3] * a[j][3];
                const float r = rsqrtf(wave_sum(ss) * (1.f / DM) + EPS);
#pragma unroll
                for (int j = 0; j < 4; ++j) { const f32x4 v = a[j] * r * *(const f32x4*)(gsrc + 4 * lane + 256 * j); *(u32x2_t*)(dst + (size_t)row * DM + 4 * lane + 256 * j) = (u32x2_t){cvtpk(v[0], v[1]), cvtpk(v[2], v[3])}; }
#pragma unroll
                for (int j = 0; j < 4; ++j) a[j] = an[j];
            }
#undef P0_LOAD
#undef P0_SRC
        }
        {
            LAS float* scr = lds + wave * (64 * 33);
            int rot = 0;
            transpose_w(w_in, 1024, DIN, WinT, 1024, 0, scr, gw, NGW, lane, rot);
            for (int i = bid * NTHREADS + tid; i < (ZLD - DIN) * 1024 / 2; i += G * NTHREADS) ((unsigned*)(WinT + (size_t)DIN * 1024))[i] = 0u;
            for (int i = bid * NTHREADS + tid; i < MH * KVL * DNOPE / 4; i += G * NTHREADS) { const f32x4 v = *(const f32x4*)(w_uk + 4 * (size_t)i); *(u32x2_t*)(WukB + 4 * (size_t)i) = (u32x2_t){cvtpk(v[0], v[1]), cvtpk(v[2], v[3])}; }
            transpose_w(w_mem_k, 1024, 256, WmkvT, 1024, 0, scr, gw, NGW, lane, rot);
            transpose_w(w_mem_v, 1024, 256, WmkvT, 1024, 256, scr, gw, NGW, lane, rot);
            transpose_w(w_uq, QL, 1536, WuqT, QL, 0, scr, gw, NGW, lane, rot);
            transpose_w(w_ret_o, 1024, 1024, WroT, 1024, 0, scr, gw, NGW, lane, rot);
            transpose_w(w_mla_o, 1024, 1024, WmoT, 1024, 0, scr, gw, NGW, lane, rot);
            transpose_w(w_x_o, 256, 1024, WxoT, 256, 0, scr, gw, NGW, lane, rot);
            transpose_w(w_out, 1024, 1024, WoT, 1024, 0, scr, gw, NGW, lane, rot);
            transpose_w(w_gate, 1024, DFF, WguT, 1024, 0, scr, gw, NGW, lane, rot, 2);
            transpose_w(w_up, 1024, DFF, WguT, 1024, 1, scr, gw, NGW, lane, rot, 2);
            transpose_w(w_down, DFF, 1024, WdT, DFF, 0, scr, gw, NGW, lane, rot);
            for (int hh = 0; hh < MH; ++hh) { transpose_w(w_uk + (size_t)hh * KVL * DNOPE, KVL, DNOPE, WukT, KVL, hh * DNOPE, scr, gw, NGW, lane, rot);
                                              transpose_w(w_uv + (size_t)hh * KVL * DVH, KVL, DVH, WuvT, KVL, hh * DVH, scr, gw, NGW, lane, rot); }
        }
    }
    SEAM(0);
    if (IN(1)) {
        static_assert(WS_MNB == WS_UB + (size_t)NT * 1024 * 2 && WS_WMKV_T == WS_WIN_T + (size_t)ZLD * 1024 * 2, "P1 stacks Ub|MNb and WinT|WmkvT");
        { pg8::Gemm g{Ub, WinT, NT + NB * NMEM, ZLD + 512, 1024, 1024, 1024}; pg8::P1Order S; S.init(G, bid); pg8::EpiP1 E{Zb, ZLD, out + O_MKP, out + O_MVP, SRGb, SGb, C_RG, C_G};
          pg8::gemm_phase<pg8::EpiP1, pg8::P1Order, true, true>(ldsb, g, S, E); }
        __syncthreads();
        { pg8::Gemm g{WinT + (size_t)C_RV * 1024, Ub, 1024, NP, 1024, 1024, 1024}; pg8::StaticOrder S; S.init(1024, NP, G, bid); pg8::EpiBf16S E{RVT, NT};
          GEMM_PHASE(pg8::EpiBf16S, ldsb, g, S, E); }
    }
    SEAM(1);
    if (IN(2)) {
        constexpr int KTP = 520;
        LAS bf16_t* Kt = (LAS bf16_t*)ldsb;
        const int ntile = NP / 64, nwork = ntile + (NS + 63) / 64;
        for (int wk = bid; wk < nwork; wk += G) {
            const bool prompt = wk < ntile; const int row_base = prompt ? wk * 64 : NP + (wk - ntile) * 64;
            __syncthreads();
            {
                const int hq = lane >> 4, f4 = (lane & 15) * 4;
                u32x2_t q1, q2, k1, k2, cv, p1, p2; u32x4_t cq8; f32x4 ca, sa, cb, sb; int p;
#define P2_LOAD(r_, Q1_, Q2_, K1_, K2_, CQ_, CV_, P1_, P2_, CA_, SA_, CB_, SB_, P_) do { const bf16_t* z_ = Zb + (size_t)(row_base + (r_)) * ZLD; P_ = pos_index(row_base + (r_)); \
                Q1_ = *(const u32x2_t*)(z_ + C_RQ + hq * RDK + f4); Q2_ = *(const u32x2_t*)(z_ + C_RQ + hq * RDK + 64 + f4); K1_ = *(const u32x2_t*)(z_ + C_RK + hq * RDK + f4); K2_ = *(const u32x2_t*)(z_ + C_RK + hq * RDK + 64 + f4); \
                CQ_ = (u32x4_t){0u, 0u, 0u, 0u}; if (lane < 48) CQ_ = *(const u32x4_t*)(z_ + C_CQ + 8 * lane); CV_ = *(const u32x2_t*)(z_ + C_CKV + 4 * lane); \
                P1_ = (u32x2_t){0u, 0u}; P2_ = P1_; CB_ = (f32x4){0.f, 0.f, 0.f, 0.f}; SB_ = CB_; \
                if (lane < 8) { P1_ = *(const u32x2_t*)(z_ + C_KPE + 4 * lane); P2_ = *(const u32x2_t*)(z_ + C_KPE + 32 + 4 * lane); CB_ = *(const f32x4*)(COSB + P_ * 32 + 4 * lane); SB_ = *(const f32x4*)(SINB + P_ * 32 + 4 * lane); } \
                CA_ = *(const f32x4*)(COSA + P_ * 64 + f4); SA_ = *(const f32x4*)(SINA + P_ * 64 + f4); } while (0)
#define BLO(x_) __builtin_bit_cast(float, (x_) << 16)
#define BHI(x_) __builtin_bit_cast(float, (x_) & 0xffff0000u)
                int r = wave;
                P2_LOAD(r, q1, q2, k1, k2, cq8, cv, p1, p2, ca, sa, cb, sb, p);
                for (; r < 64; r += NWAVES) {
                    u32x2_t q1n, q2n, k1n, k2n, cvn, p1n, p2n; u32x4_t cq8n; f32x4 can, san, cbn, sbn; int pn;
                    if (r + NWAVES < 64) P2_LOAD(r + NWAVES, q1n, q2n, k1n, k2n, cq8n, cvn, p1n, p2n, can, san, cbn, sbn, pn);
                    const int row = row_base + r; const int il = p & 127;
                    {
                        const float x1q[4] = {BLO(q1.x), BHI(q1.x), BLO(q1.y), BHI(q1.y)}, x2q[4] = {BLO(q2.x), BHI(q2.x), BLO(q2.y), BHI(q2.y)};
                        const float x1k[4] = {BLO(k1.x), BHI(k1.x), BLO(k1.y), BHI(k1.y)}, x2k[4] = {BLO(k2.x), BHI(k2.x), BLO(k2.y), BHI(k2.y)};
                        const float sc = 0.08838834764831845f;
                        float oq1[4], oq2[4], ok1[4], ok2[4];
#pragma unroll
                        for (int e = 0; e < 4; ++e) { oq1[e] = x1q[e] * ca[e] - x2q[e] * sa[e]; oq2[e] = x1q[e] * sa[e] + x2q[e] * ca[e];
                            ok1[e] = (x1k[e] * ca[e] - x2k[e] * sa[e]) * sc; ok2[e] = (x1k[e] * sa[e] + x2k[e] * ca[e]) * sc; }
                        if (prompt) {
                            const float fq = __expf((float)(il - 127) * lg_gamma(hq)), fk = 1.f / fq;
                            *(u32x2_t*)(RQt + (size_t)row * 512 + hq * RDK + f4) = (u32x2_t){cvtpk(oq1[0] * fq, oq1[1] * fq), cvtpk(oq1[2] * fq, oq1[3] * fq)};
                            *(u32x2_t*)(RQt + (size_t)row * 512 + hq * RDK + 64 + f4) = (u32x2_t){cvtpk(oq2[0] * fq, oq2[1] * fq), cvtpk(oq2[2] * fq, oq2[3] * fq)};
                            const u32x2_t kb1 = {cvtpk(ok1[0] * fk, ok1[1] * fk), cvtpk(ok1[2] * fk, ok1[3] * fk)}, kb2 = {cvtpk(ok2[0] * fk, ok2[1] * fk), cvtpk(ok2[2] * fk, ok2[3] * fk)};
                            *(u32x2_t*)(RKt + (size_t)row * 512 + hq * RDK + f4) = kb1; *(u32x2_t*)(RKt + (size_t)row * 512 + hq * RDK + 64 + f4) = kb2;
                            *(LAS u32x2_t*)(Kt + r * KTP + hq * RDK + f4) = kb1; *(LAS u32x2_t*)(Kt + r * KTP + hq * RDK + 64 + f4) = kb2;
                        } else {
                            *(f32x4*)(RQ + (size_t)row * 512 + hq * RDK + f4) = (f32x4){oq1[0], oq1[1], oq1[2], oq1[3]}; *(f32x4*)(RQ + (size_t)row * 512 + hq * RDK + 64 + f4) = (f32x4){oq2[0], oq2[1], oq2[2], oq2[3]};
                            *(f32x4*)(RK + (size_t)row * 512 + hq * RDK + f4) = (f32x4){ok1[0], ok1[1], ok1[2], ok1[3]}; *(f32x4*)(RK + (size_t)row * 512 + hq * RDK + 64 + f4) = (f32x4){ok2[0], ok2[1], ok2[2], ok2[3]};
                        }
                    }
                    {
                        const float c_[8] = {BLO(cq8.x), BHI(cq8.x), BLO(cq8.y), BHI(cq8.y), BLO(cq8.z), BHI(cq8.z), BLO(cq8.w), BHI(cq8.w)};
                        float ss = 0.f;
#pragma unroll
                        for (int e = 0; e < 8; ++e) ss += c_[e] * c_[e];
                        const float rr = rsqrtf(wave_sum(ss) * (1.f / QL) + EPS);
                        if (lane < 48) { const f32x4 g0 = *(const f32x4*)(g_qlat + 8 * lane), g1 = *(const f32x4*)(g_qlat + 8 * lane + 4);
                            *(u32x4_t*)(CQNb + (size_t)row * QL + 8 * lane) = (u32x4_t){cvtpk(c_[0] * rr * g0[0], c_[1] * rr * g0[1]), cvtpk(c_[2] * rr * g0[2], c_[3] * rr * g0[3]),
                                                                                     cvtpk(c_[4] * rr * g1[0], c_[5] * rr * g1[1]), cvtpk(c_[6] * rr * g1[2], c_[7] * rr * g1[3])}; }
                    }
                    {
                        const float v_[4] = {BLO(cv.x), BHI(cv.x), BLO(cv.y), BHI(cv.y)};
                        const float rr = rsqrtf(wave_sum(v_[0] * v_[0] + v_[1] * v_[1] + v_[2] * v_[2] + v_[3] * v_[3]) * (1.f / KVL) + EPS);
                        const f32x4 g0 = *(const f32x4*)(g_kvlat + 4 * lane); const f32x4 o_ = {v_[0] * rr * g0[0], v_[1] * rr * g0[1], v_[2] * rr * g0[2], v_[3] * rr * g0[3]};
                        float* ockv = row < NP ? out + O_CKVP + (size_t)row * KVL : out + O_CKVS + (size_t)(row - NP) * KVL;
                        *(f32x4*)(ockv + 4 * lane) = o_; *(f32x4*)(CKVN + (size_t)row * KVL + 4 * lane) = o_;
                        *(u32x2_t*)(CKVNb + (size_t)row * KVL + 4 * lane) = (u32x2_t){cvtpk(o_[0], o_[1]), cvtpk(o_[2], o_[3])};
                    }
                    if (lane < 8) {
                        const float x1[4] = {BLO(p1.x), BHI(p1.x), BLO(p1.y), BHI(p1.y)}, x2[4] = {BLO(p2.x), BHI(p2.x), BLO(p2.y), BHI(p2.y)};
                        f32x4 o1, o2;
#pragma unroll
                        for (int e = 0; e < 4; ++e) { o1[e] = x1[e] * cb[e] - x2[e] * sb[e]; o2[e] = x1[e] * sb[e] + x2[e] * cb[e]; }
                        *(f32x4*)(KPER + (size_t)row * DROPE + 4 * lane) = o1; *(f32x4*)(KPER + (size_t)row * DROPE + 32 + 4 * lane) = o2;
                        float* okpe = row < NP ? out + O_KPEP + (size_t)row * DROPE : out + O_KPES + (size_t)(row - NP) * DROPE;
                        *(f32x4*)(okpe + 4 * lane) = o1; *(f32x4*)(okpe + 32 + 4 * lane) = o2;
                        *(u32x2_t*)(KPERb + (size_t)row * DROPE + 4 * lane) = (u32x2_t){cvtpk(o1[0], o1[1]), cvtpk(o1[2], o1[3])}; *(u32x2_t*)(KPERb + (size_t)row * DROPE + 32 + 4 * lane) = (u32x2_t){cvtpk(o2[0], o2[1]), cvtpk(o2[2], o2[3])};
                    }
                    q1 = q1n; q2 = q2n; k1 = k1n; k2 = k2n; cq8 = cq8n; cv = cvn; p1 = p1n; p2 = p2n; ca = can; sa = san; cb = cbn; sb = sbn; p = pn;
                }
#undef P2_LOAD
            }
            __syncthreads();
            if (prompt) {
#pragma unroll 2
                for (int i = 0; i < 8; ++i) { const int pc = tid + i * NTHREADS, f = pc >> 3, k8 = pc & 7;
                    const LAS bf16_t* c = Kt + (8 * k8) * KTP + f;
                    pg8::u32x4 o; o.x = (unsigned)c[0] | ((unsigned)c[KTP] << 16); o.y = (unsigned)c[2 * KTP] | ((unsigned)c[3 * KTP] << 16);
                    o.z = (unsigned)c[4 * KTP] | ((unsigned)c[5 * KTP] << 16); o.w = (unsigned)c[6 * KTP] | ((unsigned)c[7 * KTP] << 16);
                    *(pg8::u32x4*)(RKtT + (size_t)f * NP + row_base + 8 * k8) = o; }
            }
        }
    }
    if (IN(2)) {
        for (int i = bid * NTHREADS + tid; i < NB * NMEM * 256; i += G * NTHREADS) { MKb[i] = f2bf(out[O_MKP + i]);
            const int f = i / (NB * NMEM), r = i - f * (NB * NMEM); MVT[i] = f2bf(out[O_MVP + (size_t)r * 256 + f]); }
    }
    SEAM(2);
    if (IN(3)) { pg8::Gemm g{CQNb, WuqT, NT, 1536, QL, QL, QL}; pg8::StaticOrder S; S.init(NT, 1536, G, bid); pg8::EpiBf16S E{Qb, 1536};
        GEMM_PHASE(pg8::EpiBf16S, ldsb, g, S, E);
        __syncthreads();
        { pg8::Gemm g2{CKVNb, WukT, NP, 1024, KVL, KVL, KVL}; pg8::StaticOrder S2; S2.init(NP, 1024, G, bid); pg8::EpiBf16S E2{KN, 1024}; GEMM_PHASE(pg8::EpiBf16S, ldsb, g2, S2, E2); }
        __syncthreads();
        { pg8::Gemm g3{WuvT, CKVNb, 1024, NP, KVL, KVL, KVL}; pg8::StaticOrder S3; S3.init(1024, NP, G, bid); pg8::EpiBf16S E3{VT, NP}; GEMM_PHASE(pg8::EpiBf16S, ldsb, g3, S3, E3); }
        ret_state_phase(ldsb, RVT, RKtT, UT, bid, G); }
    SEAM(3);
    if (IN(4)) {
        for (int idx = bid * NTHREADS + tid; idx < NB * RH * 8192; idx += G * NTHREADS) {
            const int bh = idx >> 13, e = (idx & 8191) * 4; const float g128 = __expf(128.f * lg_gamma(bh & 3));
            f32x4 u[16];
#pragma unroll
            for (int c = 0; c < 16; ++c) u[c] = __builtin_nontemporal_load((const f32x4*)(UT + (size_t)(bh * 16 + c) * 32768 + e));
            f32x4 sp = {0.f, 0.f, 0.f, 0.f}, S = sp;
#pragma unroll
            for (int c = 0; c < 16; ++c) { *(u32x2_t*)(SPT + (size_t)(bh * 16 + c) * 32768 + e) = (u32x2_t){cvtpk(sp[0], sp[1]), cvtpk(sp[2], sp[3])}; S = sp + u[c]; sp = S * g128; }
            const int dv = e >> 7, dk = e & 127; float* o_ = out + O_RETP + (size_t)bh * 32768 + (size_t)dk * RDV + dv;
            o_[0] = S[0]; o_[RDV] = S[1]; o_[2 * RDV] = S[2]; o_[3 * RDV] = S[3];
        }
        {
            const int hd = lane >> 3, f4 = (lane & 7) * 4;
            u32x2_t x1, x2; f32x4 cb, sb;
#define P4_LOAD(r_, X1_, X2_, C_, S_) do { const bf16_t* q_ = Qb + (size_t)(r_) * 1536 + hd * DQH + DNOPE + f4; X1_ = *(const u32x2_t*)q_; X2_ = *(const u32x2_t*)(q_ + 32); \
            const int p_ = pos_index(r_); C_ = *(const f32x4*)(COSB + p_ * 32 + f4); S_ = *(const f32x4*)(SINB + p_ * 32 + f4); } while (0)
            int row = gw;
            if (row < NT) P4_LOAD(row, x1, x2, cb, sb);
            for (; row < NT; row += NGW) {
                u32x2_t x1n, x2n; f32x4 cbn, sbn; const int nr = row + NGW;
                if (nr < NT) P4_LOAD(nr, x1n, x2n, cbn, sbn);
                const float a0 = __builtin_bit_cast(float, x1.x << 16), a1 = __builtin_bit_cast(float, x1.x & 0xffff0000u), a2 = __builtin_bit_cast(float, x1.y << 16), a3 = __builtin_bit_cast(float, x1.y & 0xffff0000u);
                const float b0 = __builtin_bit_cast(float, x2.x << 16), b1 = __builtin_bit_cast(float, x2.x & 0xffff0000u), b2 = __builtin_bit_cast(float, x2.y << 16), b3 = __builtin_bit_cast(float, x2.y & 0xffff0000u);
                bf16_t* o_ = QPEb + (size_t)row * 512 + hd * DROPE + f4;
                *(u32x2_t*)o_ = (u32x2_t){cvtpk(a0 * cb[0] - b0 * sb[0], a1 * cb[1] - b1 * sb[1]), cvtpk(a2 * cb[2] - b2 * sb[2], a3 * cb[3] - b3 * sb[3])};
                *(u32x2_t*)(o_ + 32) = (u32x2_t){cvtpk(a0 * sb[0] + b0 * cb[0], a1 * sb[1] + b1 * cb[1]), cvtpk(a2 * sb[2] + b2 * cb[2], a3 * sb[3] + b3 * cb[3])};
                x1 = x1n; x2 = x2n; cb = cbn; sb = sbn;
            }
#undef P4_LOAD
        }
        for (int wt = gw; wt < MH * 16 * 2; wt += NGW) {
            const int lh = wt & 1, rb = (wt >> 1) & 15, head = wt >> 5; const int l31 = lane & 31, h8 = lane >> 5;
            f32x16 acc[4];
#pragma unroll
            for (int k_ = 0; k_ < 4; ++k_)
#pragma unroll
                for (int i = 0; i < 16; ++i) acc[k_][i] = 0.f;
            const bf16_t* ap = Qb + ((size_t)NP + 32 * rb + l31) * 1536 + head * DQH + 8 * h8;
            const bf16_t* bp = WukB + ((size_t)head * KVL + 128 * lh + l31) * DNOPE + 8 * h8;
#pragma unroll
            for (int s_ = 0; s_ < 8; ++s_) { const bf16x8 a = *(const bf16x8*)(ap + 16 * s_);
#pragma unroll
                for (int k_ = 0; k_ < 4; ++k_) { const bf16x8 b_ = *(const bf16x8*)(bp + (size_t)(32 * k_) * DNOPE + 16 * s_); acc[k_] = MFMA32(a, b_, acc[k_]); } }
#pragma unroll
            for (int k_ = 0; k_ < 4; ++k_)
#pragma unroll
                for (int i = 0; i < 16; ++i) QLATb[(size_t)(32 * rb + crow(i, h8)) * 2048 + head * KVL + 128 * lh + 32 * k_ + l31] = f2bf(acc[k_][i]);
        }
    }
    SEAM(4);
    if (IN(5)) {
        auto compute_units = [&]() __attribute__((always_inline)) {
        if (args.sub & 2) for (int it = bid; it < NB * MH * 4; it += G) {
            const int pr = __builtin_amdgcn_readfirstlane(it & 3), hh = __builtin_amdgcn_readfirstlane((it >> 2) & 7), b = __builtin_amdgcn_readfirstlane(it >> 5);
#pragma unroll 1
            for (int half = 0; half < 2; ++half) { const int qb = __builtin_amdgcn_readfirstlane(half ? pr : 7 - pr); const size_t row0 = (size_t)b * SEQ + qb * 256;
                SrcMlaP src{KN, KPERb, VT, Qb, QPEb, b, hh, row0};
                flash_unit<192, 128, true>(ldsb, src, qb * 256, 4 * (qb + 1), OMLAb + row0 * 1024 + hh * DVH, 1024, 0.07216878364870322f * 1.4426950408889634f); }
        }
        if (args.sub & 4) ret_out_phase(ldsb, RQt, RKt, RVT, SPT, ORET, bid, G);
        if (args.sub & 16) for (int it = bid; it < NB * XH * 8; it += G) {
            const int qb = __builtin_amdgcn_readfirstlane(it & 7), hh = __builtin_amdgcn_readfirstlane((it >> 3) & 3), b = __builtin_amdgcn_readfirstlane(it >> 5); const size_t row0 = (size_t)b * SEQ + qb * 256;
            SrcMemP src{MKb, MVT, Zb + C_XQ, b, hh, row0};
            flash_unit<64, 64, false>(ldsb, src, 0, 4, OXb + row0 * 256 + hh * XHD, 256, 0.125f * 1.4426950408889634f);
        }
        };
        const bool compute_first = ((bid >> 3) & 1) != 0;
        if (compute_first) compute_units();
        if (args.sub & 1) for (int it = bid; it < DB * MS_NSPLIT; it += G) { const int split = __builtin_amdgcn_readfirstlane(it % MS_NSPLIT), b = __builtin_amdgcn_readfirstlane(it / MS_NSPLIT);
            mla_sample_unit(ldsb, cache_ckv, cache_kpe, page_table, QLATb, QPEb, PO, PML, b, split, 0.07216878364870322f * 1.4426950408889634f); }
        if (args.sub & 8) for (int it = bid; it < DB * RH; it += G) {
            const int h = it & 3, b = it >> 2; const float lg = lg_gamma(h);
            const float* s0 = state_ret + (size_t)it * RDK * RDV;
            float* so = out + O_RETS + (size_t)it * RDK * RDV;
            LAS float* inner = lds;
            LAS float* qk = lds + 16;
            LAS float* vls = lds + 1040;
            LAS float* red = lds + 2064;
            f32x4 sv[16], vv[4];
#pragma unroll
            for (int r = 0; r < 16; ++r) sv[r] = __builtin_nontemporal_load((const f32x4*)(s0 + (size_t)(wave + 8 * r) * RDV + 4 * lane));
#pragma unroll
            for (int j = 0; j < DS; ++j) { const u32x2_t t_ = *(const u32x2_t*)(Zb + ((size_t)NP + b * DS + j) * ZLD + C_RV + h * RDV + 4 * lane); vv[j] = (f32x4){BLO(t_.x), BHI(t_.x), BLO(t_.y), BHI(t_.y)}; }
            __syncthreads();
            for (int i = tid; i < 1024; i += NTHREADS) { const int which = i >> 9, ti = (i >> 7) & 3, d = i & 127; const size_t row = (size_t)NP + b * DS + ti;
                qk[i] = which ? RK[row * 512 + h * RDK + d] : RQ[row * 512 + h * RDK + d]; }
            if (wave == 0) {
#pragma unroll
                for (int j = 0; j < DS; ++j) *(LAS f32x4*)(vls + j * 256 + 4 * lane) = vv[j]; }
            __syncthreads();
            for (int pr = wave; pr < 16; pr += NWAVES) { const int i = pr >> 2, j = pr & 3;
                float s_ = qk[i * 128 + lane] * qk[512 + j * 128 + lane] + qk[i * 128 + 64 + lane] * qk[512 + j * 128 + 64 + lane];
                s_ = wave_sum(s_);
                if (lane == 0) inner[pr] = (j <= i) ? s_ * __expf((float)(i - j) * lg) : 0.f; }
            const float g4 = __expf(4.f * lg), gk0 = __expf(3.f * lg), gk1 = __expf(2.f * lg), gk2 = __expf(lg);
            f32x4 po[4];
#pragma unroll
            for (int i = 0; i < 4; ++i) po[i] = (f32x4){0.f, 0.f, 0.f, 0.f};
#pragma unroll
            for (int r = 0; r < 16; ++r) { const int d = wave + 8 * r; const f32x4 sx = sv[r];
                f32x4 a = sx * g4 + (gk0 * qk[512 + d]) * vv[0] + (gk1 * qk[512 + 128 + d]) * vv[1] + (gk2 * qk[512 + 256 + d]) * vv[2] + qk[512 + 384 + d] * vv[3];
                __builtin_nontemporal_store(a, (f32x4*)(so + (size_t)d * RDV + 4 * lane));
#pragma unroll
                for (int i = 0; i < 4; ++i) po[i] += qk[i * 128 + d] * sx; }
#pragma unroll
            for (int i = 0; i < 4; ++i) *(LAS f32x4*)(red + (wave * 4 + i) * 256 + 4 * lane) = po[i];
            __syncthreads();
            {
                const int i = tid >> 7, e2 = (tid & 127) * 2;
                float o0 = 0.f, o1 = 0.f;
#pragma unroll
                for (int w_ = 0; w_ < NWAVES; ++w_) { o0 += red[(w_ * 4 + i) * 256 + e2]; o1 += red[(w_ * 4 + i) * 256 + e2 + 1]; }
                const float gi = __expf((float)(i + 1) * lg); o0 *= gi; o1 *= gi;
#pragma unroll
                for (int j = 0; j < DS; ++j) { const float w_ = inner[i * 4 + j]; o0 += w_ * vls[j * 256 + e2]; o1 += w_ * vls[j * 256 + e2 + 1]; }
                *(f32x2_t*)(ORET + ((size_t)NP + b * DS + i) * 1024 + h * RDV + e2) = (f32x2_t){o0, o1};
            }
        }
        if (args.sub & 32) for (int b = bid; b < DB; b += G) {
            LAS float* sc = lds;
            LAS float* red = lds + 4096;
            const float* kb_ = cache_mem_k + (size_t)b * NMEM * 256; const float* vb_ = cache_mem_v + (size_t)b * NMEM * 256;
            f32x4 qr[4];
#pragma unroll
            for (int q = 0; q < DS; ++q) { const u32x2_t t_ = *(const u32x2_t*)(Zb + ((size_t)NP + b * DS + q) * ZLD + C_XQ + 4 * lane); qr[q] = (f32x4){BLO(t_.x), BHI(t_.x), BLO(t_.y), BHI(t_.y)}; }
            __syncthreads();
#pragma unroll 8
            for (int kk = 0; kk < 32; ++kk) { const int key = 32 * wave + kk; const f32x4 kv = __builtin_nontemporal_load((const f32x4*)(kb_ + (size_t)key * 256 + 4 * lane));
                float pq[4];
#pragma unroll
                for (int q = 0; q < 4; ++q) { float a = kv[0] * qr[q][0] + kv[1] * qr[q][1] + kv[2] * qr[q][2] + kv[3] * qr[q][3];
                    a += __shfl_xor(a, 1); a += __shfl_xor(a, 2); a += __shfl_xor(a, 4); a += __shfl_xor(a, 8); pq[q] = a; }
                if ((lane & 15) == 0) {
#pragma unroll
                    for (int q = 0; q < 4; ++q) sc[(q * 4 + (lane >> 4)) * 256 + key] = pq[q] * (0.125f * 1.4426950408889634f); } }
            __syncthreads();
            for (int rr = wave * 2; rr < wave * 2 + 2; ++rr) {
                f32x4 v = *(LAS f32x4*)(sc + rr * 256 + 4 * lane);
                const float mx = wave_max(fmaxf(fmaxf(v[0], v[1]), fmaxf(v[2], v[3])));
#pragma unroll
                for (int e = 0; e < 4; ++e) v[e] = __builtin_amdgcn_exp2f(v[e] - mx);
                const float inv = 1.f / wave_sum(v[0] + v[1] + v[2] + v[3]);
                *(LAS f32x4*)(sc + rr * 256 + 4 * lane) = v * inv; }
            __syncthreads();
            f32x4 acc[4];
#pragma unroll
            for (int q = 0; q < 4; ++q) acc[q] = (f32x4){0.f, 0.f, 0.f, 0.f};
#pragma unroll 8
            for (int kk = 0; kk < 32; ++kk) { const int key = 32 * wave + kk; const f32x4 vv = __builtin_nontemporal_load((const f32x4*)(vb_ + (size_t)key * 256 + 4 * lane));
#pragma unroll
                for (int q = 0; q < 4; ++q) acc[q] += sc[(q * 4 + (lane >> 4)) * 256 + key] * vv; }
#pragma unroll
            for (int q = 0; q < 4; ++q) *(LAS f32x4*)(red + (wave * 4 + q) * 256 + 4 * lane) = acc[q];
            __syncthreads();
            { const int q = tid >> 7, e2 = (tid & 127) * 2; float o0 = 0.f, o1 = 0.f;
#pragma unroll
              for (int w_ = 0; w_ < NWAVES; ++w_) { o0 += red[(w_ * 4 + q) * 256 + e2]; o1 += red[(w_ * 4 + q) * 256 + e2 + 1]; }
              *(unsigned*)(OXb + ((size_t)NP + b * DS + q) * 256 + e2) = cvtpk(o0, o1); }
        }
            if (!compute_first) compute_units();
    }
    SEAM(5);
    if (IN(6)) {
        for (int bt = bid; bt < NS; bt += G) {
            const int b = bt >> 2;
            const int head = wave; const float c2 = 0.07216878364870322f * 1.4426950408889634f;
            LAS float* ol = lds + wave * KVL;
            { const int t = bt & 3;
                const int qi = t * 8 + head; const size_t qrow = (size_t)b * DS + t;
                float qv[5];
#pragma unroll
                for (int c = 0; c < 5; ++c) { const int d = lane + 64 * c; const bf16_t raw = d < KVL ? QLATb[qrow * 2048 + head * KVL + d] : QPEb[(NP + qrow) * 512 + head * DROPE + (d - KVL)];
                    qv[c] = __builtin_bit_cast(float, (unsigned)raw << 16); }
                float sc[DS]; float M = -INFINITY;
#pragma unroll
                for (int j = 0; j < DS; ++j) { const size_t krow = (size_t)NP + b * DS + j; float a = 0.f;
#pragma unroll
                    for (int c = 0; c < 5; ++c) { const int d = lane + 64 * c; a += qv[c] * (d < KVL ? CKVN[krow * KVL + d] : KPER[krow * DROPE + (d - KVL)]); }
                    a = wave_sum(a) * c2; sc[j] = (j <= t) ? a : -INFINITY; M = fmaxf(M, sc[j]); }
                float ms[MS_NSPLIT], ls[MS_NSPLIT];
#pragma unroll
                for (int sp = 0; sp < MS_NSPLIT; ++sp) { const int item = b * MS_NSPLIT + sp; ms[sp] = PML[(item * 32 + qi) * 2]; ls[sp] = PML[(item * 32 + qi) * 2 + 1]; M = fmaxf(M, ms[sp]); }
                float L = 0.f; float acc[4] = {0.f, 0.f, 0.f, 0.f};
#pragma unroll
                for (int sp = 0; sp < MS_NSPLIT; ++sp) { const int item = b * MS_NSPLIT + sp; const float wgt = __builtin_amdgcn_exp2f(ms[sp] - M); L += ls[sp] * wgt;
#pragma unroll
                    for (int c = 0; c < 4; ++c) acc[c] += wgt * PO[((size_t)item * 32 + qi) * KVL + lane + 64 * c]; }
#pragma unroll
                for (int j = 0; j < DS; ++j) { const float wgt = __builtin_amdgcn_exp2f(sc[j] - M); L += wgt; const size_t krow = (size_t)NP + b * DS + j;
#pragma unroll
                    for (int c = 0; c < 4; ++c) acc[c] += wgt * CKVN[krow * KVL + lane + 64 * c]; }
                const float inv = 1.f / L;
#pragma unroll
                for (int c = 0; c < 4; ++c) ol[lane + 64 * c] = acc[c] * inv;
                __syncthreads();
                float a0 = 0.f, a1 = 0.f; const float* wv = w_uv + (size_t)head * KVL * DVH;
#pragma unroll 8
                for (int l = 0; l < KVL; ++l) { const float x = ol[l]; a0 += x * wv[(size_t)l * DVH + lane]; a1 += x * wv[(size_t)l * DVH + 64 + lane]; }
                OMLAb[((size_t)NP + qrow) * 1024 + head * DVH + lane] = f2bf(a0); OMLAb[((size_t)NP + qrow) * 1024 + head * DVH + 64 + lane] = f2bf(a1);
                __syncthreads();
            }
        }
        {
            f32x4 a[4]; u32x2_t gz[4];
#define P6_LOAD(r_, A_, B_) do { _Pragma("unroll") for (int j_ = 0; j_ < 4; ++j_) { A_[j_] = *(const f32x4*)(ORET + (size_t)(r_) * 1024 + 4 * lane + 256 * j_); \
                                                                              B_[j_] = *(const u32x2_t*)(SRGb + (size_t)(r_) * 1024 + 4 * lane + 256 * j_); } } while (0)
            int row = gw;
            if (row < NT) P6_LOAD(row, a, gz);
            for (; row < NT; row += NGW) {
                f32x4 an[4]; u32x2_t gn[4]; const int nr = row + NGW;
                if (nr < NT) P6_LOAD(nr, an, gn);
#pragma unroll
                for (int j = 0; j < 4; ++j) {
                    const float ss = wave_sum(a[j][0] * a[j][0] + a[j][1] * a[j][1] + a[j][2] * a[j][2] + a[j][3] * a[j][3]);
                    const float r = rsqrtf(ss * (1.f / RDV) + EPS);
                    float o_[4];
#pragma unroll
                    for (int e = 0; e < 4; ++e) { const unsigned gw_ = e < 2 ? gz[j].x : gz[j].y; o_[e] = __builtin_bit_cast(float, (e & 1) ? (gw_ & 0xffff0000u) : (gw_ << 16)) * a[j][e] * r; }
                    *(u32x2_t*)(ORETNb + (size_t)row * 1024 + 4 * lane + 256 * j) = (u32x2_t){cvtpk(o_[0], o_[1]), cvtpk(o_[2], o_[3])};
                }
#pragma unroll
                for (int j = 0; j < 4; ++j) { a[j] = an[j]; gz[j] = gn[j]; }
            }
#undef P6_LOAD
        }
    }
    SEAM(6);
    if (IN(7)) {
        pg8::StaticOrder S; S.init(NP, 1024, G, bid);
        { pg8::Gemm g{ORETNb, WroT, NP, 1024, 1024, 1024, 1024}; pg8::EpiGate<0> E{SGb, T0b, T0b, 1024}; GEMM_PHASE(pg8::EpiGate<0>, ldsb, g, S, E); }
        __syncthreads();
        { pg8::Gemm g{OMLAb, WmoT, NP, 1024, 1024, 1024, 1024}; pg8::EpiGate<1> E{SGb + 1024, T0b, T1b, 1024}; GEMM_PHASE(pg8::EpiGate<1>, ldsb, g, S, E); }
        __syncthreads();
        { pg8::Gemm g{OXb, WxoT, NP, 1024, 256, 256, 256}; pg8::EpiGate<1> E{SGb + 2048, T1b, MIXb, 1024}; GEMM_PHASE(pg8::EpiGate<1>, ldsb, g, S, E); }
        __syncthreads();
        { pg8::Gemm g{ORETNb, WroT, NT, 1024, 256, 1024, 1024, 256}; pg8::SplitOrder SS{4, bid}; pg8::EpiPart E{PART}; GEMM_SPLIT(ldsb, g, SS, E); }
        __syncthreads();
        { pg8::Gemm g{OMLAb, WmoT, NT, 1024, 256, 1024, 1024, 256}; pg8::SplitOrder SS{4, (bid + 224) % G}; pg8::EpiPart E{PART + (size_t)4 * 512 * 1024}; GEMM_SPLIT(ldsb, g, SS, E); }
        __syncthreads();
        { pg8::Gemm g{OXb, WxoT, NT, 1024, 256, 256, 256, 256}; pg8::SplitOrder SS{1, (bid + 128) % G}; pg8::EpiPart E{PART + (size_t)8 * 512 * 1024}; GEMM_SPLIT(ldsb, g, SS, E); }
    }
    SEAM(7);
    if (IN(8)) {
        for (int i = bid * NTHREADS + tid; i < NS * 256; i += G * NTHREADS) { const int r = i >> 8, c4 = (i & 255) * 4; const size_t o_ = (size_t)r * 1024 + c4;
            f32x4 mix = {0.f, 0.f, 0.f, 0.f};
#pragma unroll
            for (int br = 0; br < 3; ++br) { f32x4 a = *(const f32x4*)(PART + (size_t)(br == 2 ? 8 : 4 * br) * (512 * 1024) + o_);
                if (br < 2) {
#pragma unroll
                    for (int k_ = 1; k_ < 4; ++k_) a += *(const f32x4*)(PART + (size_t)(4 * br + k_) * (512 * 1024) + o_); }
                const u32x2_t gq = *(const u32x2_t*)(SGb + (size_t)(NP + r) * 3072 + br * 1024 + c4);
                mix[0] += a[0] * __builtin_bit_cast(float, gq.x << 16); mix[1] += a[1] * __builtin_bit_cast(float, gq.x & 0xffff0000u);
                mix[2] += a[2] * __builtin_bit_cast(float, gq.y << 16); mix[3] += a[3] * __builtin_bit_cast(float, gq.y & 0xffff0000u); }
            *(u32x2_t*)(MIXb + (size_t)(NP + r) * 1024 + c4) = (u32x2_t){cvtpk(mix[0], mix[1]), cvtpk(mix[2], mix[3])}; }
    }
    SEAM(8);
    if (IN(9)) { pg8::Gemm g{MIXb, WoT, NP, 1024, 1024, 1024, 1024}; pg8::StaticOrder S; S.init(NP, 1024, G, bid); pg8::EpiF32S E{HP, 1024, 0, 0};
        GEMM_PHASE(pg8::EpiF32S, ldsb, g, S, E);
        __syncthreads();
        { pg8::Gemm g2{MIXb, WoT, NT, 1024, 256, 1024, 1024, 256}; pg8::SplitOrder SS{4, bid}; pg8::EpiPart E2{PART}; GEMM_SPLIT(ldsb, g2, SS, E2); } }
    SEAM(9);
    if (IN(10)) {
        f32x4 gp[4], gf[4], a[4], b[4];
#pragma unroll
        for (int j = 0; j < 4; ++j) { gp[j] = *(const f32x4*)(g_mix_post + 4 * lane + 256 * j); gf[j] = *(const f32x4*)(g_ffn_pre + 4 * lane + 256 * j); }
#define P10_LOAD(r_, A_, B_) do { const float* xr_ = (r_) < NP ? x_prompt + (size_t)(r_) * DM : x_sample + (size_t)((r_) - NP) * DM; \
        _Pragma("unroll") for (int j_ = 0; j_ < 4; ++j_) { B_[j_] = *(const f32x4*)(xr_ + 4 * lane + 256 * j_); \
            if ((r_) < NP) A_[j_] = *(const f32x4*)(HP + (size_t)(r_) * DM + 4 * lane + 256 * j_); \
            else { const float* p_ = PART + (size_t)((r_) - NP) * DM + 4 * lane + 256 * j_; A_[j_] = (*(const f32x4*)p_ + *(const f32x4*)(p_ + 512 * 1024)) + (*(const f32x4*)(p_ + 2 * 512 * 1024) + *(const f32x4*)(p_ + 3 * 512 * 1024)); } } } while (0)
        int row = gw;
        if (row < NT) P10_LOAD(row, a, b);
        for (; row < NT; row += NGW) {
            f32x4 an[4], bn[4]; const int nr = row + NGW;
            if (nr < NT) P10_LOAD(nr, an, bn);
            float ss = 0.f;
#pragma unroll
            for (int j = 0; j < 4; ++j) ss += a[j][0] * a[j][0] + a[j][1] * a[j][1] + a[j][2] * a[j][2] + a[j][3] * a[j][3];
            float r = rsqrtf(wave_sum(ss) * (1.f / DM) + EPS); ss = 0.f;
#pragma unroll
            for (int j = 0; j < 4; ++j) { a[j] = b[j] + a[j] * r * gp[j]; *(f32x4*)(H + (size_t)row * DM + 4 * lane + 256 * j) = a[j];
                ss += a[j][0] * a[j][0] + a[j][1] * a[j][1] + a[j][2] * a[j][2] + a[j][3] * a[j][3]; }
            r = rsqrtf(wave_sum(ss) * (1.f / DM) + EPS);
#pragma unroll
            for (int j = 0; j < 4; ++j) { const f32x4 f_ = a[j] * r * gf[j]; *(u32x2_t*)(Fb + (size_t)row * DM + 4 * lane + 256 * j) = (u32x2_t){cvtpk(f_[0], f_[1]), cvtpk(f_[2], f_[3])}; }
#pragma unroll
            for (int j = 0; j < 4; ++j) { a[j] = an[j]; b[j] = bn[j]; }
        }
#undef P10_LOAD
    }
    SEAM(10);
    if (IN(11)) {
        pg8::Gemm g{Fb, WguT, NT, 2 * DFF, 1024, 1024, 1024}; pg8::StaticOrder S; S.init(NT, 2 * DFF, G, bid); pg8::EpiSwiGLU E{ACTb, DFF};
        GEMM_PHASE(pg8::EpiSwiGLU, ldsb, g, S, E);
    }
    SEAM(11);
    if (IN(13)) { pg8::Gemm g{ACTb, WdT, NP, 1024, DFF, DFF, DFF}; pg8::StaticOrder S; S.init(NP, 1024, G, bid); pg8::EpiF32S E{FO, 1024, 0, 0};
        GEMM_PHASE(pg8::EpiF32S, ldsb, g, S, E);
        __syncthreads();
        { pg8::Gemm g2{ACTb, WdT, NT, 1024, 256, DFF, DFF, 256}; pg8::SplitOrder SS{11, bid}; pg8::EpiPart E2{PART}; GEMM_SPLIT(ldsb, g2, SS, E2); } }
    SEAM(13);
    if (IN(14)) {
        f32x4 gp[4], a[4], b[4];
#pragma unroll
        for (int j = 0; j < 4; ++j) gp[j] = *(const f32x4*)(g_ffn_post + 4 * lane + 256 * j);
#define P14_LOAD(r_, A_, B_) do { _Pragma("unroll") for (int j_ = 0; j_ < 4; ++j_) { B_[j_] = *(const f32x4*)(H + (size_t)(r_) * DM + 4 * lane + 256 * j_); \
            if ((r_) < NP) A_[j_] = *(const f32x4*)(FO + (size_t)(r_) * DM + 4 * lane + 256 * j_); \
            else { const float* p_ = PART + (size_t)((r_) - NP) * DM + 4 * lane + 256 * j_; f32x4 a_ = *(const f32x4*)p_; \
                _Pragma("unroll") for (int k_ = 1; k_ < 11; ++k_) a_ += *(const f32x4*)(p_ + (size_t)k_ * 512 * 1024); A_[j_] = a_; } } } while (0)
        int row = gw;
        if (row < NT) P14_LOAD(row, a, b);
        for (; row < NT; row += NGW) {
            f32x4 an[4], bn[4]; const int nr = row + NGW;
            if (nr < NT) P14_LOAD(nr, an, bn);
            float ss = 0.f;
#pragma unroll
            for (int j = 0; j < 4; ++j) ss += a[j][0] * a[j][0] + a[j][1] * a[j][1] + a[j][2] * a[j][2] + a[j][3] * a[j][3];
            const float r = rsqrtf(wave_sum(ss) * (1.f / DM) + EPS);
            float* y = row < NP ? out + O_YP + (size_t)row * DM : out + O_YS + (size_t)(row - NP) * DM;
#pragma unroll
            for (int j = 0; j < 4; ++j) *(f32x4*)(y + 4 * lane + 256 * j) = b[j] + a[j] * r * gp[j];
#pragma unroll
            for (int j = 0; j < 4; ++j) { a[j] = an[j]; b[j] = bn[j]; }
        }
#undef P14_LOAD
    }
#undef IN
#undef SEAM
}
#undef x_prompt
#undef x_sample
#undef mem_prompt
#undef cache_ckv
#undef cache_kpe
#undef page_table
#undef state_ret
#undef cache_mem_k
#undef cache_mem_v
#undef g_mix_pre
#undef g_mix_post
#undef g_ffn_pre
#undef g_ffn_post
#undef g_mem
#undef g_qlat
#undef g_kvlat
#undef w_in
#undef w_uq
#undef w_uk
#undef w_uv
#undef w_mem_k
#undef w_mem_v
#undef w_ret_o
#undef w_mla_o
#undef w_x_o
#undef w_out
#undef w_gate
#undef w_up
#undef w_down
#undef COSA
#undef SINA
#undef COSB
#undef SINB
#undef U
#undef MN
#undef Zb
#undef RQ
#undef RK
#undef CQN
#undef CKVN
#undef KPER
#undef Q
#undef QLAT
#undef QPE
#undef ORET
#undef OLAT
#undef OX
#undef OMLA
#undef ORETN
#undef ARET
#undef AMLA
#undef AX
#undef MIX
#undef HP
#undef H
#undef F
#undef GU
#undef FO
#undef WinT
#undef WmkvT
#undef WuqT
#undef WroT
#undef WmoT
#undef WxoT
#undef WoT
#undef WguT
#undef WdT
#undef Ub
#undef MNb
#undef CQNb
#undef ORETNb
#undef OMLAb
#undef OXb
#undef MIXb
#undef Fb
#undef ACTb
#undef WukT
#undef WuvT
#undef CKVNb
#undef KPERb
#undef XQb
#undef MKb
#undef MVT
#undef KN
#undef VT
#undef Qb
#undef RQt
#undef RKt
#undef RKtT
#undef RVT
#undef UT
#undef SPT
#undef QPEb
#undef WukB
#undef PART
#undef SGb
#undef SRGb
#undef T0b
#undef T1b
#undef QLATb
#undef PO
#undef PML
constexpr int N_PHASES = 15;
}

extern "C" void kernel_launch(void* const* d_in, const int* in_sizes, int n_in, void* d_out, int out_size, void* d_ws, size_t ws_size, hipStream_t stream) {
    static int grid = 0;
    if (grid == 0) {
        if (n_in != 29 || (size_t)out_size != O_END || ws_size < WS_END) { fprintf(stderr, "kernel_launch: unexpected shapes: n_in %d out %d ws %zu (need %zu)\n", n_in, out_size, ws_size, (size_t)WS_END); grid = -1; return; }
        int dev = 0, cus = 0, per_cu = 0;
        if (hipGetDevice(&dev) != hipSuccess || hipDeviceGetAttribute(&cus, hipDeviceAttributeMultiprocessorCount, dev) != hipSuccess) { grid = -1; return; }
        if (hipFuncSetAttribute((const void*)fwd_kernel, hipFuncAttributeMaxDynamicSharedMemorySize, LDS_BYTES) != hipSuccess) { fprintf(stderr, "kernel_launch: hipFuncSetAttribute failed\n"); grid = -1; return; }
        if (hipOccupancyMaxActiveBlocksPerMultiprocessor(&per_cu, (const void*)fwd_kernel, NTHREADS, LDS_BYTES) != hipSuccess || per_cu < 1) { fprintf(stderr, "kernel_launch: occupancy query says %d\n", per_cu); per_cu = 1; }
        (void)hipGetLastError();
        grid = cus;
    }
    if (grid < 0) return;
    (void)hipMemsetAsync((char*)d_ws + WS_CTL, 0, CTL_BYTES, stream);
    Args a{};
    for (int i = 0; i < 29; ++i) a.in[i] = (const float*)d_in[i];
    a.out = (float*)d_out; a.ws = (unsigned char*)d_ws;
#if MK_ONE_LAUNCH
    a.ph_lo = 0; a.ph_hi = N_PHASES; a.sub = 0xff;
    hipLaunchKernelGGL(fwd_kernel, dim3(grid), dim3(NTHREADS), LDS_BYTES, stream, a);
#if PROBE_DUP >= 0
    a.ph_lo = PROBE_DUP; a.ph_hi = PROBE_DUP + 1; a.sub = PROBE_SUB;
    hipLaunchKernelGGL(fwd_kernel, dim3(grid), dim3(NTHREADS), LDS_BYTES, stream, a);
#endif
#else
    a.sub = 0xff; for (int p = 0; p < N_PHASES; ++p) { a.ph_lo = p; a.ph_hi = p + 1; hipLaunchKernelGGL(fwd_kernel, dim3(grid), dim3(NTHREADS), LDS_BYTES, stream, a); }
#endif
}
```

Measured before the change: 1.532 ms.

## Fuse the three branch output GEMMs into one K-concatenated gated GEMM; store residuals in bf16

The retention, MLA and cross-attention outputs now go into one concatenated activation buffer (row stride 2304), and the three output weights are transposed into a matching concatenated weight. A single GEMM with K=2304 replaces three GEMMs plus the intermediate T0/T1 round trips. Per-branch sigmoid gates are applied by rescaling the accumulator at the K seams with gate ratios, then multiplying by the last gate in the epilogue. The sample-row split-K path is also merged into one 9-way split. Separately, the HP, H and FO intermediates are stored as bf16 instead of fp32 to cut memory traffic. The cost is lower precision on the residual stream and possible error from dividing one gate by another.

```diff
diff --git a/kernel.hip b/kernel.hip
--- a/kernel.hip
+++ b/kernel.hip
@@ -120,6 +120,9 @@
 constexpr size_t WS_WUKB = WS_T1B + (size_t)NT * 1024 * 2;
 constexpr size_t WS_END = WS_WUKB + (size_t)8 * 256 * 128 * 2;
 
+static_assert(WS_OMLAB == WS_ORETNB + (size_t)NT * 1024 * 2 && WS_OXB == WS_OMLAB + (size_t)NT * 1024 * 2 && WS_MIXB == WS_OXB + (size_t)NT * 256 * 2, "CATb = [o_ret_n | o_mla | o_x] rows of 2304");
+static_assert(WS_WMO_T == WS_WRO_T + (size_t)1024 * 1024 * 2 && WS_WXO_T == WS_WMO_T + (size_t)1024 * 1024 * 2 && WS_WO_T == WS_WXO_T + (size_t)1024 * 256 * 2, "WcatT = [w_ret_o | w_mla_o | w_x_o]^T rows of 2304");
+constexpr int CATLD = 2304;
 constexpr int CW_BAR = 4096;
 
 #define XB_TMO      128
@@ -198,6 +201,7 @@
 }
 DI float sigmoidf_(float x) { return 1.f / (1.f + expf(-x)); }
 DI float siluf_(float x) { return x / (1.f + expf(-x)); }
+DI f32x4 bf4_to_f32(unsigned lo, unsigned hi) { return (f32x4){__builtin_bit_cast(float, lo << 16), __builtin_bit_cast(float, lo & 0xffff0000u), __builtin_bit_cast(float, hi << 16), __builtin_bit_cast(float, hi & 0xffff0000u)}; }
 DI int pos_index(int row) { return row < NP ? (row & (SEQ - 1)) : SEQ + ((row - NP) & (DS - 1)); }
 DI float lg_gamma(int h) { return h == 0 ? -0.03174869831458027f : h == 1 ? -0.015748356968139112f : h == 2 ? -0.007843177461025892f : -0.003913899321136329f; }
 
@@ -233,7 +237,7 @@
     __device__ __forceinline__ void done(const Unit&) const {}
 };
 struct EpiPart {
-    static constexpr bool PERM = false, AFTER_DRAIN = false;
+    static constexpr bool PERM = false, AFTER_DRAIN = false, HAS_MID = false;
     float* C;
     __device__ __forceinline__ void operator()(const f32x4 (&acc)[2][2][4][2], const Unit& u, int wr, int wc, int fr, int fq) const {
         const int row0 = (u.pm - 64) * BM + wr * 64 + fr, col0 = u.pn * BM + wc * 32 + 4 * fq; float* base = C + (size_t)u.ks * (512 * 1024);
@@ -262,7 +266,7 @@
     __device__ __forceinline__ void done(const Unit&) const {}
 };
 struct EpiP1 {
-    static constexpr bool PERM = true, AFTER_DRAIN = false;
+    static constexpr bool PERM = true, AFTER_DRAIN = false, HAS_MID = false;
     bf16_t* Zp; int ldz; float* mk; float* mv; bf16_t* srg; bf16_t* sg; int c_rg, c_g;
     __device__ __forceinline__ void operator()(const f32x4 (&acc)[2][2][4][2], const Unit& u, int wr, int wc, int fr, int fq) const {
         if (u.pm >= 66) {
@@ -293,7 +297,7 @@
     }
 };
 struct EpiF32S {
-    static constexpr bool PERM = false, AFTER_DRAIN = false;
+    static constexpr bool PERM = false, AFTER_DRAIN = false, HAS_MID = false;
     float* C; int ldc; int split_tiles; size_t split_stride;
     __device__ __forceinline__ void operator()(const f32x4 (&acc)[2][2][4][2], const Unit& u, int wr, int wc, int fr, int fq) const {
         int pn = u.pn; float* base = C; if (split_tiles) { const int t = pn / split_tiles; base += (size_t)t * split_stride; pn -= t * split_tiles; }
@@ -309,7 +313,7 @@
     }
 };
 struct EpiBf16S {
-    static constexpr bool PERM = true, AFTER_DRAIN = false;
+    static constexpr bool PERM = true, AFTER_DRAIN = false, HAS_MID = false;
     bf16_t* O; int ldc;
     __device__ __forceinline__ void operator()(const f32x4 (&acc)[2][2][4][2], const Unit& u, int wr, int wc, int fr, int fq) const {
         const int row0 = u.pm * BM + wr * 64 + fr, col0 = u.pn * BM + wc * 32 + 8 * fq;
@@ -324,7 +328,7 @@
     }
 };
 struct EpiSwiGLU {
-    static constexpr bool PERM = true, AFTER_DRAIN = false;
+    static constexpr bool PERM = true, AFTER_DRAIN = false, HAS_MID = false;
     bf16_t* O; int ldc;
     __device__ __forceinline__ void operator()(const f32x4 (&acc)[2][2][4][2], const Unit& u, int wr, int wc, int fr, int fq) const {
         const int row0 = u.pm * BM + wr * 64 + fr, col0 = u.pn * (BM / 2) + wc * 16 + 4 * fq;
@@ -341,7 +345,7 @@
     }
 };
 template <int MODE  > struct EpiGate {
-    static constexpr bool PERM = true, AFTER_DRAIN = false;
+    static constexpr bool PERM = true, AFTER_DRAIN = false, HAS_MID = false;
     const bf16_t* sg; const bf16_t* tin; bf16_t* tout; int ldc;
     __device__ __forceinline__ void operator()(const f32x4 (&acc)[2][2][4][2], const Unit& u, int wr, int wc, int fr, int fq) const {
         const int row0 = u.pm * BM + wr * 64 + fr, col0 = u.pn * BM + wc * 32 + 8 * fq;
@@ -360,9 +364,44 @@
                     *(u32x4*)(tout + r * ldc + c) = w; } }
     }
 };
+struct EpiGate3 {
+    static constexpr bool PERM = true, AFTER_DRAIN = false, HAS_MID = true;
+    const bf16_t* sg; bf16_t* out; int ldc; int t1, t2;
+    __device__ __forceinline__ void mid(f32x4 (&acc)[2][2][4][2], const Unit& u, int wr, int wc, int fr, int fq, int seam) const {
+        int row0 = u.pm * BM + wr * 64 + fr, col0 = u.pn * BM + wc * 32 + 8 * fq;
+        asm volatile("" : "+v"(row0), "+v"(col0));
+#pragma unroll
+        for (int ai = 0; ai < 2; ++ai)
+#pragma unroll
+            for (int m = 0; m < 4; ++m) { const bf16_t* gp = sg + (size_t)(row0 + ai * HALF + m * 16) * 3072 + seam * 1024 + col0;
+#pragma unroll
+                for (int bj = 0; bj < 2; ++bj) { const u32x4 ga = *(const u32x4*)(gp + bj * HALF), gb = *(const u32x4*)(gp + 1024 + bj * HALF);
+#define EG3_R(a_, b_, hi_) (fmaxf(__builtin_bit_cast(float, (hi_) ? ((a_) & 0xffff0000u) : ((a_) << 16)), 1e-30f) * __builtin_amdgcn_rcpf(fmaxf(__builtin_bit_cast(float, (hi_) ? ((b_) & 0xffff0000u) : ((b_) << 16)), 1e-30f)))
+                    acc[ai][bj][m][0][0] *= EG3_R(ga.x, gb.x, 0); acc[ai][bj][m][0][1] *= EG3_R(ga.x, gb.x, 1); acc[ai][bj][m][0][2] *= EG3_R(ga.y, gb.y, 0); acc[ai][bj][m][0][3] *= EG3_R(ga.y, gb.y, 1);
+                    acc[ai][bj][m][1][0] *= EG3_R(ga.z, gb.z, 0); acc[ai][bj][m][1][1] *= EG3_R(ga.z, gb.z, 1); acc[ai][bj][m][1][2] *= EG3_R(ga.w, gb.w, 0); acc[ai][bj][m][1][3] *= EG3_R(ga.w, gb.w, 1);
+#undef EG3_R
+                } }
+    }
+    __device__ __forceinline__ void operator()(const f32x4 (&acc)[2][2][4][2], const Unit& u, int wr, int wc, int fr, int fq) const {
+        const int row0 = u.pm * BM + wr * 64 + fr, col0 = u.pn * BM + wc * 32 + 8 * fq;
+#pragma unroll
+        for (int ai = 0; ai < 2; ++ai)
+#pragma unroll
+            for (int m = 0; m < 4; ++m) { const size_t r = (size_t)(row0 + ai * HALF + m * 16);
+#pragma unroll
+                for (int bj = 0; bj < 2; ++bj) { const int c = col0 + bj * HALF;
+                    const u32x4 gq = *(const u32x4*)(sg + r * 3072 + 2048 + c); const f32x4 v0 = acc[ai][bj][m][0], v1 = acc[ai][bj][m][1]; u32x4 w;
+#define EG3_G(g_, hi_) fmaxf(__builtin_bit_cast(float, (hi_) ? ((g_) & 0xffff0000u) : ((g_) << 16)), 1e-30f)
+                    w.x = cvt_pk_bf16(v0[0] * EG3_G(gq.x, 0), v0[1] * EG3_G(gq.x, 1)); w.y = cvt_pk_bf16(v0[2] * EG3_G(gq.y, 0), v0[3] * EG3_G(gq.y, 1));
+                    w.z = cvt_pk_bf16(v1[0] * EG3_G(gq.z, 0), v1[1] * EG3_G(gq.z, 1)); w.w = cvt_pk_bf16(v1[2] * EG3_G(gq.w, 0), v1[3] * EG3_G(gq.w, 1));
+#undef EG3_G
+                    *(u32x4*)(out + r * ldc + c) = w; } }
+    }
+};
 template <class Epi, class Sched, bool ALIGN_EPI = false, bool SP2 = false>
 __device__ __forceinline__ void gemm_phase(LAS unsigned char* lds, const Gemm g, const Sched& S, const Epi& E) {
-    const int tid = threadIdx.x, wid = __builtin_amdgcn_readfirstlane(tid >> 6), lane = tid & 63, wr = wid >> 2, wc = wid & 3, fr = lane & 15, fq = lane >> 4;
+    int tid_ = threadIdx.x; asm volatile("" : "+v"(tid_));
+    const int tid = tid_, wid = __builtin_amdgcn_readfirstlane(tid >> 6), lane = tid & 63, wr = wid >> 2, wc = wid & 3, fr = lane & 15, fq = lane >> 4;
     const int K = g.K, nt = K / BK;
     unsigned voffA[2], voffB[2];
 #pragma unroll
@@ -423,6 +462,7 @@
             const char* a2 = last ? nA : cA + (size_t)(t + 2) * kstep; const char* b2 = last ? nB : cB + (size_t)(t + 2) * kstep;
             const char* a3 = a2 + kstep; const char* b3 = b2 + kstep;
             if (last && has_next) S.a_ready(nxt);
+            if constexpr (Epi::HAS_MID) { if (t == E.t1 || t == E.t2) E.mid(acc, cur, wr, wc, fr, fq, t == E.t1 ? 0 : 1); }
             if constexpr (SP2) {
             PG8_LDB(B0, 0, 0); PG8_LDB(B1, 0, 1); PG8_SCHED; PG8_LDA(At, 0, 0); PG8_STAGE(PG8_SA(1, 1), a1 + hstepA, voffA);
             PG8_WAIT_V(8); PG8_WAIT_L(0); PG8_BAR; PG8_MMA(0, 0, At, B0); PG8_MMA(0, 1, At, B1); PG8_BAR; PG8_SCHED;
@@ -1098,14 +1138,16 @@
 #define AMLA ((float*)(ws + WS_AMLA))
 #define AX ((float*)(ws + WS_AX))
 #define MIX ((float*)(ws + WS_MIX))
-#define HP ((float*)(ws + WS_HP))
-#define H ((float*)(ws + WS_H))
+#define HPb ((bf16_t*)(ws + WS_HP))
+#define Hb ((bf16_t*)(ws + WS_H))
 #define F ((float*)(ws + WS_F))
 #define GU ((float*)(ws + WS_GG))
-#define FO ((float*)(ws + WS_FO))
+#define FOb ((bf16_t*)(ws + WS_FO))
 #define WinT ((bf16_t*)(ws + WS_WIN_T))
 #define WmkvT ((bf16_t*)(ws + WS_WMKV_T))
 #define WuqT ((bf16_t*)(ws + WS_WUQ_T))
+#define WcatT ((bf16_t*)(ws + WS_WRO_T))
+#define CATb ((bf16_t*)(ws + WS_ORETNB))
 #define WroT ((bf16_t*)(ws + WS_WRO_T))
 #define WmoT ((bf16_t*)(ws + WS_WMO_T))
 #define WxoT ((bf16_t*)(ws + WS_WXO_T))
@@ -1191,9 +1233,9 @@
             transpose_w(w_mem_k, 1024, 256, WmkvT, 1024, 0, scr, gw, NGW, lane, rot);
             transpose_w(w_mem_v, 1024, 256, WmkvT, 1024, 256, scr, gw, NGW, lane, rot);
             transpose_w(w_uq, QL, 1536, WuqT, QL, 0, scr, gw, NGW, lane, rot);
-            transpose_w(w_ret_o, 1024, 1024, WroT, 1024, 0, scr, gw, NGW, lane, rot);
-            transpose_w(w_mla_o, 1024, 1024, WmoT, 1024, 0, scr, gw, NGW, lane, rot);
-            transpose_w(w_x_o, 256, 1024, WxoT, 256, 0, scr, gw, NGW, lane, rot);
+            transpose_w(w_ret_o, 1024, 1024, WcatT, CATLD, 0, scr, gw, NGW, lane, rot);
+            transpose_w(w_mla_o, 1024, 1024, WcatT + 1024, CATLD, 0, scr, gw, NGW, lane, rot);
+            transpose_w(w_x_o, 256, 1024, WcatT + 2048, CATLD, 0, scr, gw, NGW, lane, rot);
             transpose_w(w_out, 1024, 1024, WoT, 1024, 0, scr, gw, NGW, lane, rot);
             transpose_w(w_gate, 1024, DFF, WguT, 1024, 0, scr, gw, NGW, lane, rot, 2);
             transpose_w(w_up, 1024, DFF, WguT, 1024, 1, scr, gw, NGW, lane, rot, 2);
@@ -1370,13 +1412,13 @@
 #pragma unroll 1
             for (int half = 0; half < 2; ++half) { const int qb = __builtin_amdgcn_readfirstlane(half ? pr : 7 - pr); const size_t row0 = (size_t)b * SEQ + qb * 256;
                 SrcMlaP src{KN, KPERb, VT, Qb, QPEb, b, hh, row0};
-                flash_unit<192, 128, true>(ldsb, src, qb * 256, 4 * (qb + 1), OMLAb + row0 * 1024 + hh * DVH, 1024, 0.07216878364870322f * 1.4426950408889634f); }
+                flash_unit<192, 128, true>(ldsb, src, qb * 256, 4 * (qb + 1), CATb + row0 * CATLD + 1024 + hh * DVH, CATLD, 0.07216878364870322f * 1.4426950408889634f); }
         }
         if (args.sub & 4) ret_out_phase(ldsb, RQt, RKt, RVT, SPT, ORET, bid, G);
         if (args.sub & 16) for (int it = bid; it < NB * XH * 8; it += G) {
             const int qb = __builtin_amdgcn_readfirstlane(it & 7), hh = __builtin_amdgcn_readfirstlane((it >> 3) & 3), b = __builtin_amdgcn_readfirstlane(it >> 5); const size_t row0 = (size_t)b * SEQ + qb * 256;
             SrcMemP src{MKb, MVT, Zb + C_XQ, b, hh, row0};
-            flash_unit<64, 64, false>(ldsb, src, 0, 4, OXb + row0 * 256 + hh * XHD, 256, 0.125f * 1.4426950408889634f);
+            flash_unit<64, 64, false>(ldsb, src, 0, 4, CATb + row0 * CATLD + 2048 + hh * XHD, CATLD, 0.125f * 1.4426950408889634f);
         }
         };
         const bool compute_first = ((bid >> 3) & 1) != 0;
@@ -1470,7 +1512,7 @@
             { const int q = tid >> 7, e2 = (tid & 127) * 2; float o0 = 0.f, o1 = 0.f;
 #pragma unroll
               for (int w_ = 0; w_ < NWAVES; ++w_) { o0 += red[(w_ * 4 + q) * 256 + e2]; o1 += red[(w_ * 4 + q) * 256 + e2 + 1]; }
-              *(unsigned*)(OXb + ((size_t)NP + b * DS + q) * 256 + e2) = cvtpk(o0, o1); }
+              *(unsigned*)(CATb + ((size_t)NP + b * DS + q) * CATLD + 2048 + e2) = cvtpk(o0, o1); }
         }
             if (!compute_first) compute_units();
     }
@@ -1511,7 +1553,7 @@
                 float a0 = 0.f, a1 = 0.f; const float* wv = w_uv + (size_t)head * KVL * DVH;
 #pragma unroll 8
                 for (int l = 0; l < KVL; ++l) { const float x = ol[l]; a0 += x * wv[(size_t)l * DVH + lane]; a1 += x * wv[(size_t)l * DVH + 64 + lane]; }
-                OMLAb[((size_t)NP + qrow) * 1024 + head * DVH + lane] = f2bf(a0); OMLAb[((size_t)NP + qrow) * 1024 + head * DVH + 64 + lane] = f2bf(a1);
+                CATb[((size_t)NP + qrow) * CATLD + 1024 + head * DVH + lane] = f2bf(a0); CATb[((size_t)NP + qrow) * CATLD + 1024 + head * DVH + 64 + lane] = f2bf(a1);
                 __syncthreads();
             }
         }
@@ -1531,7 +1573,7 @@
                     float o_[4];
 #pragma unroll
                     for (int e = 0; e < 4; ++e) { const unsigned gw_ = e < 2 ? gz[j].x : gz[j].y; o_[e] = __builtin_bit_cast(float, (e & 1) ? (gw_ & 0xffff0000u) : (gw_ << 16)) * a[j][e] * r; }
-                    *(u32x2_t*)(ORETNb + (size_t)row * 1024 + 4 * lane + 256 * j) = (u32x2_t){cvtpk(o_[0], o_[1]), cvtpk(o_[2], o_[3])};
+                    *(u32x2_t*)(CATb + (size_t)row * CATLD + 4 * lane + 256 * j) = (u32x2_t){cvtpk(o_[0], o_[1]), cvtpk(o_[2], o_[3])};
                 }
 #pragma unroll
                 for (int j = 0; j < 4; ++j) { a[j] = an[j]; gz[j] = gn[j]; }
@@ -1541,18 +1583,10 @@
     }
     SEAM(6);
     if (IN(7)) {
-        pg8::StaticOrder S; S.init(NP, 1024, G, bid);
-        { pg8::Gemm g{ORETNb, WroT, NP, 1024, 1024, 1024, 1024}; pg8::EpiGate<0> E{SGb, T0b, T0b, 1024}; GEMM_PHASE(pg8::EpiGate<0>, ldsb, g, S, E); }
+        { pg8::StaticOrder S; S.init(NP, 1024, G, bid); pg8::Gemm g{CATb, WcatT, NP, 1024, CATLD, CATLD, CATLD}; pg8::EpiGate3 E{SGb, MIXb, 1024, 16, 32};
+          pg8::gemm_phase<pg8::EpiGate3, pg8::StaticOrder, true, true>(ldsb, g, S, E); }
         __syncthreads();
-        { pg8::Gemm g{OMLAb, WmoT, NP, 1024, 1024, 1024, 1024}; pg8::EpiGate<1> E{SGb + 1024, T0b, T1b, 1024}; GEMM_PHASE(pg8::EpiGate<1>, ldsb, g, S, E); }
-        __syncthreads();
-        { pg8::Gemm g{OXb, WxoT, NP, 1024, 256, 256, 256}; pg8::EpiGate<1> E{SGb + 2048, T1b, MIXb, 1024}; GEMM_PHASE(pg8::EpiGate<1>, ldsb, g, S, E); }
-        __syncthreads();
-        { pg8::Gemm g{ORETNb, WroT, NT, 1024, 256, 1024, 1024, 256}; pg8::SplitOrder SS{4, bid}; pg8::EpiPart E{PART}; GEMM_SPLIT(ldsb, g, SS, E); }
-        __syncthreads();
-        { pg8::Gemm g{OMLAb, WmoT, NT, 1024, 256, 1024, 1024, 256}; pg8::SplitOrder SS{4, (bid + 224) % G}; pg8::EpiPart E{PART + (size_t)4 * 512 * 1024}; GEMM_SPLIT(ldsb, g, SS, E); }
-        __syncthreads();
-        { pg8::Gemm g{OXb, WxoT, NT, 1024, 256, 256, 256, 256}; pg8::SplitOrder SS{1, (bid + 128) % G}; pg8::EpiPart E{PART + (size_t)8 * 512 * 1024}; GEMM_SPLIT(ldsb, g, SS, E); }
+        { pg8::Gemm g{CATb, WcatT, NT, 1024, 256, CATLD, CATLD, 256}; pg8::SplitOrder SS{9, bid}; pg8::EpiPart E{PART}; GEMM_SPLIT(ldsb, g, SS, E); }
     }
     SEAM(7);
     if (IN(8)) {
@@ -1569,8 +1603,8 @@
             *(u32x2_t*)(MIXb + (size_t)(NP + r) * 1024 + c4) = (u32x2_t){cvtpk(mix[0], mix[1]), cvtpk(mix[2], mix[3])}; }
     }
     SEAM(8);
-    if (IN(9)) { pg8::Gemm g{MIXb, WoT, NP, 1024, 1024, 1024, 1024}; pg8::StaticOrder S; S.init(NP, 1024, G, bid); pg8::EpiF32S E{HP, 1024, 0, 0};
-        GEMM_PHASE(pg8::EpiF32S, ldsb, g, S, E);
+    if (IN(9)) { pg8::Gemm g{MIXb, WoT, NP, 1024, 1024, 1024, 1024}; pg8::StaticOrder S; S.init(NP, 1024, G, bid); pg8::EpiBf16S E{HPb, 1024};
+        GEMM_PHASE(pg8::EpiBf16S, ldsb, g, S, E);
         __syncthreads();
         { pg8::Gemm g2{MIXb, WoT, NT, 1024, 256, 1024, 1024, 256}; pg8::SplitOrder SS{4, bid}; pg8::EpiPart E2{PART}; GEMM_SPLIT(ldsb, g2, SS, E2); } }
     SEAM(9);
@@ -1580,7 +1614,7 @@
         for (int j = 0; j < 4; ++j) { gp[j] = *(const f32x4*)(g_mix_post + 4 * lane + 256 * j); gf[j] = *(const f32x4*)(g_ffn_pre + 4 * lane + 256 * j); }
 #define P10_LOAD(r_, A_, B_) do { const float* xr_ = (r_) < NP ? x_prompt + (size_t)(r_) * DM : x_sample + (size_t)((r_) - NP) * DM; \
         _Pragma("unroll") for (int j_ = 0; j_ < 4; ++j_) { B_[j_] = *(const f32x4*)(xr_ + 4 * lane + 256 * j_); \
-            if ((r_) < NP) A_[j_] = *(const f32x4*)(HP + (size_t)(r_) * DM + 4 * lane + 256 * j_); \
+            if ((r_) < NP) { const u32x2_t h_ = *(const u32x2_t*)(HPb + (size_t)(r_) * DM + 4 * lane + 256 * j_); A_[j_] = bf4_to_f32(h_.x, h_.y); } \
             else { const float* p_ = PART + (size_t)((r_) - NP) * DM + 4 * lane + 256 * j_; A_[j_] = (*(const f32x4*)p_ + *(const f32x4*)(p_ + 512 * 1024)) + (*(const f32x4*)(p_ + 2 * 512 * 1024) + *(const f32x4*)(p_ + 3 * 512 * 1024)); } } } while (0)
         int row = gw;
         if (row < NT) P10_LOAD(row, a, b);
@@ -1592,7 +1626,7 @@
             for (int j = 0; j < 4; ++j) ss += a[j][0] * a[j][0] + a[j][1] * a[j][1] + a[j][2] * a[j][2] + a[j][3] * a[j][3];
             float r = rsqrtf(wave_sum(ss) * (1.f / DM) + EPS); ss = 0.f;
 #pragma unroll
-            for (int j = 0; j < 4; ++j) { a[j] = b[j] + a[j] * r * gp[j]; *(f32x4*)(H + (size_t)row * DM + 4 * lane + 256 * j) = a[j];
+            for (int j = 0; j < 4; ++j) { a[j] = b[j] + a[j] * r * gp[j]; *(u32x2_t*)(Hb + (size_t)row * DM + 4 * lane + 256 * j) = (u32x2_t){cvtpk(a[j][0], a[j][1]), cvtpk(a[j][2], a[j][3])};
                 ss += a[j][0] * a[j][0] + a[j][1] * a[j][1] + a[j][2] * a[j][2] + a[j][3] * a[j][3]; }
             r = rsqrtf(wave_sum(ss) * (1.f / DM) + EPS);
 #pragma unroll
@@ -1608,8 +1642,8 @@
         GEMM_PHASE(pg8::EpiSwiGLU, ldsb, g, S, E);
     }
     SEAM(11);
-    if (IN(13)) { pg8::Gemm g{ACTb, WdT, NP, 1024, DFF, DFF, DFF}; pg8::StaticOrder S; S.init(NP, 1024, G, bid); pg8::EpiF32S E{FO, 1024, 0, 0};
-        GEMM_PHASE(pg8::EpiF32S, ldsb, g, S, E);
+    if (IN(13)) { pg8::Gemm g{ACTb, WdT, NP, 1024, DFF, DFF, DFF}; pg8::StaticOrder S; S.init(NP, 1024, G, bid); pg8::EpiBf16S E{FOb, 1024};
+        GEMM_PHASE(pg8::EpiBf16S, ldsb, g, S, E);
         __syncthreads();
         { pg8::Gemm g2{ACTb, WdT, NT, 1024, 256, DFF, DFF, 256}; pg8::SplitOrder SS{11, bid}; pg8::EpiPart E2{PART}; GEMM_SPLIT(ldsb, g2, SS, E2); } }
     SEAM(13);
@@ -1617,8 +1651,8 @@
         f32x4 gp[4], a[4], b[4];
 #pragma unroll
         for (int j = 0; j < 4; ++j) gp[j] = *(const f32x4*)(g_ffn_post + 4 * lane + 256 * j);
-#define P14_LOAD(r_, A_, B_) do { _Pragma("unroll") for (int j_ = 0; j_ < 4; ++j_) { B_[j_] = *(const f32x4*)(H + (size_t)(r_) * DM + 4 * lane + 256 * j_); \
-            if ((r_) < NP) A_[j_] = *(const f32x4*)(FO + (size_t)(r_) * DM + 4 * lane + 256 * j_); \
+#define P14_LOAD(r_, A_, B_) do { _Pragma("unroll") for (int j_ = 0; j_ < 4; ++j_) { { const u32x2_t h_ = *(const u32x2_t*)(Hb + (size_t)(r_) * DM + 4 * lane + 256 * j_); B_[j_] = bf4_to_f32(h_.x, h_.y); } \
+            if ((r_) < NP) { const u32x2_t f_ = *(const u32x2_t*)(FOb + (size_t)(r_) * DM + 4 * lane + 256 * j_); A_[j_] = bf4_to_f32(f_.x, f_.y); } \
             else { const float* p_ = PART + (size_t)((r_) - NP) * DM + 4 * lane + 256 * j_; f32x4 a_ = *(const f32x4*)p_; \
                 _Pragma("unroll") for (int k_ = 1; k_ < 11; ++k_) a_ += *(const f32x4*)(p_ + (size_t)k_ * 512 * 1024); A_[j_] = a_; } } } while (0)
         int row = gw;
@@ -1694,14 +1728,16 @@
 #undef AMLA
 #undef AX
 #undef MIX
-#undef HP
-#undef H
+#undef HPb
+#undef Hb
 #undef F
 #undef GU
-#undef FO
+#undef FOb
 #undef WinT
 #undef WmkvT
 #undef WuqT
+#undef WcatT
+#undef CATb
 #undef WroT
 #undef WmoT
 #undef WxoT
```

After: 1.509 ms. No clear change (-1.5%).
